# Kernel optimization log

Measured on AMD Instinct MI355X. Metric: run time of the kernel, lower is better.

The kernel has to match this reference:

```python
import math
import jax, jax.numpy as jnp
from jax import lax
import numpy as np


D_MODEL = 1024
BATCH = 8
SEQ = 4096
DEPTH = 1
DEC_BATCH = 2
DEC_SEQ = 8192

HEAD_DIM = 64
D_MIX = D_MODEL
D_A = D_MIX // 2
D_B = D_MIX - D_A
HA = D_A // HEAD_DIM
HKV_A = 2
G_A = HA // HKV_A
HB = D_B // (2 * HEAD_DIM)
WINDOW = 128
BLK = 128
N_BUCKETS = 32
HALF_BUCKETS = N_BUCKETS // 2
MAX_EXACT = HALF_BUCKETS // 2
MAX_DIST = 128
ALPHA = (2.0 * DEPTH) ** 0.25
BETA = (8.0 * DEPTH) ** -0.25
LN_EPS = 1e-5
SUBLN_EPS = 1e-5
NEG_INF = -1e30
SPLIT_SIZES = (D_A, HKV_A * HEAD_DIM, HKV_A * HEAD_DIM, D_A, D_B, D_B, D_B, D_B)
SPLIT_OFFSETS = tuple(int(v) for v in np.cumsum(SPLIT_SIZES)[:-1])
D_IN = int(sum(SPLIT_SIZES))


def t5_bucket(rel):
    sign = jnp.where(rel > 0, HALF_BUCKETS, 0)
    n = jnp.abs(rel)
    nf = jnp.maximum(n, 1).astype(jnp.float32)
    large = MAX_EXACT + (jnp.log(nf / MAX_EXACT) / math.log(MAX_DIST / MAX_EXACT)
                         * (HALF_BUCKETS - MAX_EXACT)).astype(jnp.int32)
    large = jnp.minimum(large, HALF_BUCKETS - 1)
    return (sign + jnp.where(n < MAX_EXACT, n, large)).astype(jnp.int32)


def layer_norm(x, g, b):
    xf = x.astype(jnp.float32)
    mu = jnp.mean(xf, -1, keepdims=True)
    var = jnp.mean(jnp.square(xf - mu), -1, keepdims=True)
    y = (xf - mu) * lax.rsqrt(var + LN_EPS) * g.astype(jnp.float32) + b.astype(jnp.float32)
    return y.astype(x.dtype)


def rms_norm(x, w):
    xf = x.astype(jnp.float32)
    y = xf * lax.rsqrt(jnp.mean(jnp.square(xf), -1, keepdims=True) + SUBLN_EPS) * w.astype(jnp.float32)
    return y.astype(x.dtype)


def window_gqa(q, k, v, sink, rel_bias):
    B, S, _ = q.shape
    NB = S // BLK
    qb = q.reshape(B, NB, BLK, HKV_A, G_A, HEAD_DIM)
    pad = ((0, 0), (WINDOW, WINDOW), (0, 0), (0, 0))
    kp = jnp.pad(k.reshape(B, S, HKV_A, HEAD_DIM), pad).reshape(B, NB + 2, BLK, HKV_A, HEAD_DIM)
    vp = jnp.pad(v.reshape(B, S, HKV_A, HEAD_DIM), pad).reshape(B, NB + 2, BLK, HKV_A, HEAD_DIM)
    kw = jnp.concatenate([kp[:, :-2], kp[:, 1:-1], kp[:, 2:]], axis=2)
    vw = jnp.concatenate([vp[:, :-2], vp[:, 1:-1], vp[:, 2:]], axis=2)
    a = jnp.arange(BLK, dtype=jnp.int32)[:, None]
    kk = jnp.arange(3 * BLK, dtype=jnp.int32)[None, :]
    rel = kk - BLK - a
    bias = rel_bias[:, :HA][t5_bucket(rel)].astype(jnp.float32)
    bias = bias.transpose(2, 0, 1).reshape(HKV_A, G_A, BLK, 3 * BLK)
    kpos = jnp.arange(NB, dtype=jnp.int32)[:, None, None] * BLK + kk[None] - BLK
    valid = (jnp.abs(rel) <= WINDOW)[None] & (kpos >= 0) & (kpos < S)
    logits = jnp.einsum('bnqhgd,bnkhd->bnhgqk', qb, kw).astype(jnp.float32) * (HEAD_DIM ** -0.5)
    logits = jnp.where(valid[None, :, None, None], logits + bias[None, None], NEG_INF)
    s = sink.reshape(HKV_A, G_A)[None, None, :, :, None, None].astype(jnp.float32)
    m = jnp.maximum(jnp.max(logits, -1, keepdims=True), s)
    e = jnp.exp(logits - m)
    p = e / (jnp.sum(e, -1, keepdims=True) + jnp.exp(s - m))
    o = jnp.einsum('bnhgqk,bnkhd->bnqhgd', p.astype(v.dtype), vw)
    return o.reshape(B, S, HA * HEAD_DIM)


def diff_attention(q, k, v, lq1, lk1, lq2, lk2, subln_w, rel_bias, lambda_init):
    B, S, _ = q.shape
    NB = S // BLK
    E = 2 * HEAD_DIM
    qh = q.reshape(B, NB, BLK, HB, 2, HEAD_DIM).transpose(1, 0, 2, 3, 4, 5)
    kh = k.reshape(B, S, HB, 2, HEAD_DIM)
    vh = v.reshape(B, S, HB, E)
    lam = (jnp.exp(jnp.sum(lq1.astype(jnp.float32) * lk1.astype(jnp.float32)))
           - jnp.exp(jnp.sum(lq2.astype(jnp.float32) * lk2.astype(jnp.float32))) + lambda_init)
    table = rel_bias[:, HA:].astype(jnp.float32)
    kpos = jnp.arange(S, dtype=jnp.int32)

    def block(args):
        qb, i = args
        qpos = i * BLK + jnp.arange(BLK, dtype=jnp.int32)
        bias = table[t5_bucket(kpos[None, :] - qpos[:, None])].transpose(2, 0, 1)
        logits = jnp.einsum('bqhmd,bkhmd->bhmqk', qb, kh).astype(jnp.float32) * (HEAD_DIM ** -0.5)
        p = jax.nn.softmax(logits + bias[None, :, None], axis=-1)
        w = p[:, :, 0] - lam * p[:, :, 1]
        return jnp.einsum('bhqk,bkhe->bqhe', w.astype(vh.dtype), vh)

    o = lax.map(block, (qh, jnp.arange(NB, dtype=jnp.int32)))
    o = o.transpose(1, 0, 2, 3, 4).reshape(B, S, HB, E)
    o = rms_norm(o, subln_w) * (1.0 - lambda_init)
    return o.reshape(B, S, HB * E)


def hybrid_layer(x, c, w_in, w_out, w_ada, b_ada, ln_g, ln_b, sink,
                 lq1, lk1, lq2, lk2, subln_w, rel_bias, lambda_init):
    mod = jax.nn.silu(c) @ w_ada + b_ada
    shift, scale, gate = jnp.split(mod, 3, axis=-1)
    u = x * (1.0 + scale[:, None]) + shift[:, None]
    proj = u @ w_in
    qa, ka, va, ga, qb, kb, vb, gb = jnp.split(proj, SPLIT_OFFSETS, axis=-1)
    oa = window_gqa(qa, ka, va, sink, rel_bias) * jax.nn.silu(ga)
    ob = diff_attention(qb, kb, vb, lq1, lk1, lq2, lk2, subln_w, rel_bias, lambda_init) * jax.nn.silu(gb)
    h = jnp.concatenate([oa, ob], axis=-1) @ w_out
    return layer_norm(ALPHA * x + gate[:, None] * h, ln_g, ln_b)


def setup_inputs(seed: int = 0) -> dict:
    key = jax.random.key(seed)
    ks = jax.random.split(key, 20)
    f32 = jnp.float32
    col_scale = np.ones((D_IN,), np.float32)
    off = np.concatenate([[0], np.cumsum(SPLIT_SIZES)])
    for idx in (2, 6):
        col_scale[off[idx]:off[idx + 1]] = BETA
    w_in = jax.random.normal(ks[4], (DEPTH, D_MODEL, D_IN), f32) * (D_MODEL ** -0.5) * jnp.asarray(col_scale)
    return {
        'x_prompt': jax.random.normal(ks[0], (BATCH, SEQ, D_MODEL), f32),
        'x_sample': jax.random.normal(ks[1], (DEC_BATCH, DEC_SEQ, D_MODEL), f32),
        'c_prompt': jax.random.normal(ks[2], (BATCH, D_MODEL), f32),
        'c_sample': jax.random.normal(ks[3], (DEC_BATCH, D_MODEL), f32),
        'w_in': w_in,
        'w_out': jax.random.normal(ks[5], (DEPTH, D_MIX, D_MODEL), f32) * (D_MIX ** -0.5) * BETA,
        'w_ada': jax.random.normal(ks[6], (DEPTH, D_MODEL, 3 * D_MODEL), f32) * (D_MODEL ** -0.5),
        'b_ada': jax.random.normal(ks[7], (DEPTH, 3 * D_MODEL), f32) * 0.02,
        'ln_g': 1.0 + 0.02 * jax.random.normal(ks[8], (DEPTH, D_MODEL), f32),
        'ln_b': 0.02 * jax.random.normal(ks[9], (DEPTH, D_MODEL), f32),
        'attn_sink': jax.random.normal(ks[10], (DEPTH, HA), f32),
        'lambda_q1': 0.1 * jax.random.normal(ks[11], (DEPTH, HEAD_DIM), f32),
        'lambda_k1': 0.1 * jax.random.normal(ks[12], (DEPTH, HEAD_DIM), f32),
        'lambda_q2': 0.1 * jax.random.normal(ks[13], (DEPTH, HEAD_DIM), f32),
        'lambda_k2': 0.1 * jax.random.normal(ks[14], (DEPTH, HEAD_DIM), f32),
        'subln_w': 1.0 + 0.02 * jax.random.normal(ks[15], (DEPTH, 2 * HEAD_DIM), f32),
        'rel_bias': 0.5 * jax.random.normal(ks[16], (N_BUCKETS, HA + HB), f32),
    }


def reference(x_prompt, x_sample, c_prompt, c_sample, w_in, w_out, w_ada, b_ada,
              ln_g, ln_b, attn_sink, lambda_q1, lambda_k1, lambda_q2, lambda_k2,
              subln_w, rel_bias):
    xp = x_prompt
    xs = x_sample
    for l in range(DEPTH):
        lambda_init = 0.8 - 0.6 * math.exp(-0.3 * l)
        xp = hybrid_layer(xp, c_prompt, w_in[l], w_out[l], w_ada[l], b_ada[l], ln_g[l], ln_b[l],
                          attn_sink[l], lambda_q1[l], lambda_k1[l], lambda_q2[l], lambda_k2[l],
                          subln_w[l], rel_bias, lambda_init)
        xs = hybrid_layer(xs, c_sample, w_in[l], w_out[l], w_ada[l], b_ada[l], ln_g[l], ln_b[l],
                          attn_sink[l], lambda_q1[l], lambda_k1[l], lambda_q2[l], lambda_k2[l],
                          subln_w[l], rel_bias, lambda_init)
    y_prompt = xp
    y_sample = xs
    return (y_prompt, y_sample)
```

## Files before the change

### kernel.hip

```cpp
#include <hip/hip_runtime.h>
#include <cstdio>
#include <cstdint>

#ifndef MK_N_LAUNCHES
#define MK_N_LAUNCHES 1
#endif
constexpr int N_LAUNCHES = MK_N_LAUNCHES;
constexpr int PER_PHASE = 6;

constexpr int DM = 1024, NTOK = 49152, NPROMPT = 32768, DIN = 3328, SEQ_P = 4096, SEQ_S = 8192;
constexpr float ALPHA = 1.189207115002721f;
constexpr float LN_EPS = 1e-5f, SUBLN_EPS = 1e-5f, LAMBDA_INIT = 0.2f;
__device__ __forceinline__ int tok_batch(int m) { return m < NPROMPT ? (m >> 12) : 8 + ((m - NPROMPT) >> 13); }
__device__ __forceinline__ int t5_bucket(int rel) {
    const int n = rel < 0 ? -rel : rel;
    const int b = n < 8 ? n : n < 12 ? 8 : n < 16 ? 9 : n < 23 ? 10 : n < 32 ? 11 : n < 46 ? 12 : n < 64 ? 13 : n < 91 ? 14 : 15;
    return b + (rel > 0 ? 16 : 0);
}
__device__ __forceinline__ float silu_f(float x) { return x * __builtin_amdgcn_rcpf(1.f + __builtin_amdgcn_exp2f(-1.4426950408889634f * x)); }

namespace pg8 {
#define PG8_LAS __attribute__((address_space(3)))
typedef unsigned short bf16_t;
typedef short bf16x8 __attribute__((ext_vector_type(8)));
typedef float f32x4 __attribute__((ext_vector_type(4)));
typedef unsigned u32x4 __attribute__((ext_vector_type(4)));
constexpr int BM = 256, BK = 64, HALF = 128, HTB = HALF * BK * 2  , STAGE_BYTES = 8 * HTB, NXCD = 8, WGM = 8;

__host__ __device__ __forceinline__ int lds_byte(int r, int c) { const int st = (r >> 4) * 2 + (c >> 5), rr = r & 15, cc = c & 31, ob = rr * 64 + cc * 2; return st * 1024 + (ob ^ (((ob >> 9) & 1) << 5)); }
__host__ __device__ __forceinline__ void stage_rc(int b, int& R, int& C) { const int st = b / 1024, sb = b % 1024, swz = sb ^ (((sb >> 9) & 1) << 5); R = (st >> 1) * 16 + swz / 64; C = (st & 1) * 32 + (swz % 64) / 2; }
__host__ __device__ __forceinline__ int perm32(int rho) { const int n = rho >> 4, i = rho & 15; return 8 * (i >> 2) + 4 * n + (i & 3); }

struct Unit { int pm, pn; };
struct Gemm { const bf16_t* A; const bf16_t* Bt; int M, N, K; };

struct StaticOrder {
    int nM, nN, nwg, G, c;
    __host__ __device__ void init(int M, int N, int G_, int c_) { nM = M / BM; nN = N / BM; nwg = nM * nN; G = G_; c = c_; }
    __host__ __device__ bool next(int i, Unit& u) const {
        const long L = (long)i * G + c; if (L >= nwg) return false;
        int wgid = (int)L; { const int q = nwg / NXCD, r = nwg % NXCD, xcd = wgid % NXCD, off = wgid / NXCD; wgid = (xcd < r ? xcd * (q + 1) : r * (q + 1) + (xcd - r) * q) + off; }
        const int nig = WGM * nN, gid = wgid / nig, fm = gid * WGM, gsz = (nM - fm) < WGM ? (nM - fm) : WGM;
        u.pm = fm + ((wgid % nig) % gsz); u.pn = (wgid % nig) / gsz; return true;
    }
    __device__ __forceinline__ void a_ready(const Unit&) const {}
    __device__ __forceinline__ void done(const Unit&) const {}
};

__device__ __forceinline__ unsigned cvt_pk_bf16(float lo, float hi) { unsigned r; asm volatile("v_cvt_pk_bf16_f32 %0, %1, %2" : "=v"(r) : "v"(lo), "v"(hi)); return r; }
struct EpiProj {
    static constexpr bool PERM = true, AFTER_DRAIN = false;
    bf16_t* O; int ldc;
    __device__ __forceinline__ void operator()(const f32x4 (&acc)[2][2][4][2], const Unit& u, int wr, int wc, int fr, int fq) const {
        const int row0 = u.pm * BM + wr * 64 + fr, col0 = u.pn * BM + wc * 32 + 8 * fq;
        const bool act = (u.pn == 3 || u.pn == 4 || u.pn == 11 || u.pn == 12);
#pragma unroll
        for (int ai = 0; ai < 2; ++ai)
#pragma unroll
            for (int m = 0; m < 4; ++m) { bf16_t* rowp = O + (size_t)(row0 + ai * HALF + m * 16) * ldc + col0;
#pragma unroll
                for (int bj = 0; bj < 2; ++bj) { f32x4 v0 = acc[ai][bj][m][0], v1 = acc[ai][bj][m][1];
                    if (act) { v0 = (f32x4){silu_f(v0[0]), silu_f(v0[1]), silu_f(v0[2]), silu_f(v0[3])}; v1 = (f32x4){silu_f(v1[0]), silu_f(v1[1]), silu_f(v1[2]), silu_f(v1[3])}; }
                    u32x4 w; w.x = cvt_pk_bf16(v0[0], v0[1]); w.y = cvt_pk_bf16(v0[2], v0[3]); w.z = cvt_pk_bf16(v1[0], v1[1]); w.w = cvt_pk_bf16(v1[2], v1[3]);
                    *(u32x4*)(rowp + bj * HALF) = w; } }
    }
};
struct EpiResid {
    static constexpr bool PERM = false, AFTER_DRAIN = false;
    const float* xp; const float* xs; const float* mod; float* out;
    __device__ __forceinline__ void operator()(const f32x4 (&acc)[2][2][4][2], const Unit& u, int wr, int wc, int fr, int fq) const {
        const int rowt = u.pm * BM; const int b = tok_batch(rowt);
        const float* gate = mod + b * 3072 + 2048;
        const float* xb = rowt < NPROMPT ? xp + (size_t)rowt * DM : xs + (size_t)(rowt - NPROMPT) * DM;
        const int col0 = u.pn * BM + wc * 32 + 4 * fq;
        f32x4 gv[2][2];
#pragma unroll
        for (int bj = 0; bj < 2; ++bj)
#pragma unroll
            for (int n = 0; n < 2; ++n) gv[bj][n] = *(const f32x4*)(gate + col0 + bj * HALF + n * 16);
#pragma unroll
        for (int ai = 0; ai < 2; ++ai)
#pragma unroll
            for (int m = 0; m < 4; ++m) { const int r = ai * HALF + wr * 64 + m * 16 + fr; const size_t off = (size_t)r * DM + col0;
#pragma unroll
                for (int bj = 0; bj < 2; ++bj)
#pragma unroll
                    for (int n = 0; n < 2; ++n) { const f32x4 xv = *(const f32x4*)(xb + off + bj * HALF + n * 16);
                        *(f32x4*)(out + (size_t)rowt * DM + off + bj * HALF + n * 16) = xv * ALPHA + gv[bj][n] * acc[ai][bj][m][n]; }
                if (m & 1) asm volatile("" ::: "memory"); }
    }
};

template <class Epi, class Sched, bool ALIGN_EPI = false, bool SP2 = false>
__device__ __forceinline__ void gemm_phase(PG8_LAS unsigned char* lds, const Gemm g, const Sched& S, const Epi& E) {
    const int tid = threadIdx.x, wid = __builtin_amdgcn_readfirstlane(tid >> 6), lane = tid & 63, wr = wid >> 2, wc = wid & 3, fr = lane & 15, fq = lane >> 4;
    const int K = g.K, nt = K / BK;
    unsigned voffA[2], voffB[2];
#pragma unroll
    for (int i = 0; i < 2; ++i) { int R, C; stage_rc(tid * 16 + i * 8192, R, C); const int Rb = Epi::PERM ? ((R & ~31) + perm32(R & 31)) : R;
        voffA[i] = (unsigned)(R * K + C) * 2u; voffB[i] = (unsigned)(Rb * K + C) * 2u; }
    const size_t kstep = (size_t)(BK * 2);
    const size_t hstep = (size_t)HALF * K * 2;
    const size_t tstep = 2 * hstep;
    const unsigned ldsw = (unsigned)wid * 1024u;
    const int aoff = lds_byte(wr * 64 + fr, fq * 8), boff = lds_byte(wc * 32 + fr, fq * 8);
#define PG8_SA(b, h) (((b) * 2 + (h)) * HTB)
#define PG8_SB(b, h) ((4 + (b) * 2 + (h)) * HTB)
#define PG8_STAGE(bufoff, gbase, voff) do { _Pragma("unroll") for (int _i = 0; _i < 2; ++_i) \
        __builtin_amdgcn_global_load_lds((const unsigned*)((const char*)(gbase) + (voff)[_i]), (PG8_LAS unsigned*)(lds + (bufoff) + ldsw + _i * 8192), 16, 0, 0); } while (0)
#define PG8_LDA(dst, b, h) do { _Pragma("unroll") for (int m = 0; m < 4; ++m) _Pragma("unroll") for (int k = 0; k < 2; ++k) dst[m][k] = *(const PG8_LAS bf16x8*)(lds + PG8_SA(b, h) + aoff + m * 2048 + k * 1024); } while (0)
#define PG8_LDB(dst, b, h) do { _Pragma("unroll") for (int n = 0; n < 2; ++n) _Pragma("unroll") for (int k = 0; k < 2; ++k) dst[n][k] = *(const PG8_LAS bf16x8*)(lds + PG8_SB(b, h) + boff + n * 2048 + k * 1024); } while (0)
#define PG8_MMA(ai, bj, At, Bt) do { __builtin_amdgcn_s_setprio(1); _Pragma("unroll") for (int m = 0; m < 4; ++m) _Pragma("unroll") for (int n = 0; n < 2; ++n) _Pragma("unroll") for (int k = 0; k < 2; ++k) \
        acc[ai][bj][m][n] = __builtin_amdgcn_mfma_f32_16x16x32_bf16(Bt[n][k], At[m][k], acc[ai][bj][m][n], 0, 0, 0); __builtin_amdgcn_s_setprio(0); } while (0)
#define PG8_WAIT_V(n) asm volatile("s_waitcnt vmcnt(" #n ")" ::: "memory")
#define PG8_WAIT_L(n) asm volatile("s_waitcnt lgkmcnt(" #n ")" ::: "memory")
#define PG8_BAR __builtin_amdgcn_s_barrier()
#define PG8_SCHED __builtin_amdgcn_sched_barrier(0)
    Unit cur, nxt; int ui = 0;
    if (!S.next(0, cur)) return;
    f32x4 acc[2][2][4][2];
#pragma unroll
    for (int a = 0; a < 2; ++a)
#pragma unroll
        for (int b = 0; b < 2; ++b)
#pragma unroll
            for (int m = 0; m < 4; ++m)
#pragma unroll
                for (int n = 0; n < 2; ++n) acc[a][b][m][n] = (f32x4){0.f, 0.f, 0.f, 0.f};
    bf16x8 At[4][2], B0[2][2], B1[2][2];
    const char* cA = (const char*)g.A + (size_t)cur.pm * tstep; const char* cB = (const char*)g.Bt + (size_t)cur.pn * tstep;
    S.a_ready(cur);
    if constexpr (SP2) {
        PG8_STAGE(PG8_SB(0, 0), cB, voffB); PG8_STAGE(PG8_SB(0, 1), cB + hstep, voffB); PG8_STAGE(PG8_SA(0, 0), cA, voffA); PG8_STAGE(PG8_SA(0, 1), cA + hstep, voffA);
        if (wr == 1) PG8_BAR;
        PG8_WAIT_V(2); PG8_BAR;
        PG8_STAGE(PG8_SB(1, 0), cB + kstep, voffB); PG8_STAGE(PG8_SA(1, 0), cA + kstep, voffA); PG8_STAGE(PG8_SB(1, 1), cB + hstep + kstep, voffB);
        PG8_WAIT_V(6); PG8_BAR;
    } else {
        PG8_STAGE(PG8_SB(0, 0), cB, voffB); PG8_STAGE(PG8_SA(0, 0), cA, voffA); PG8_STAGE(PG8_SB(0, 1), cB + hstep, voffB); PG8_STAGE(PG8_SA(0, 1), cA + hstep, voffA);
        if (wr == 1) PG8_BAR;
        PG8_WAIT_V(4); PG8_BAR;
        PG8_STAGE(PG8_SB(1, 0), cB + kstep, voffB); PG8_STAGE(PG8_SA(1, 0), cA + kstep, voffA); PG8_STAGE(PG8_SB(1, 1), cB + hstep + kstep, voffB);
        PG8_WAIT_V(6); PG8_BAR;
    }
    for (;;) {
        const bool has_next = S.next(ui + 1, nxt);
        const char* nA = has_next ? (const char*)g.A + (size_t)nxt.pm * tstep : cA; const char* nB = has_next ? (const char*)g.Bt + (size_t)nxt.pn * tstep : cB;
        for (int t = 0; t < nt; t += 2) {
            const bool last = (t == nt - 2);
            const char* a1 = cA + (size_t)(t + 1) * kstep;
            const char* a2 = last ? nA : cA + (size_t)(t + 2) * kstep; const char* b2 = last ? nB : cB + (size_t)(t + 2) * kstep;
            const char* a3 = a2 + kstep; const char* b3 = b2 + kstep;
            if (last && has_next) S.a_ready(nxt);
            if constexpr (SP2) {
            PG8_LDB(B0, 0, 0); PG8_LDB(B1, 0, 1); PG8_SCHED; PG8_LDA(At, 0, 0); PG8_STAGE(PG8_SA(1, 1), a1 + hstep, voffA);
            PG8_WAIT_V(8); PG8_WAIT_L(0); PG8_BAR; PG8_MMA(0, 0, At, B0); PG8_MMA(0, 1, At, B1); PG8_BAR; PG8_SCHED;
            PG8_LDA(At, 0, 1); PG8_STAGE(PG8_SB(0, 0), b2, voffB); PG8_STAGE(PG8_SB(0, 1), b2 + hstep, voffB); PG8_STAGE(PG8_SA(0, 0), a2, voffA);
            PG8_WAIT_V(8); PG8_WAIT_L(0); PG8_BAR; PG8_MMA(1, 0, At, B0); PG8_MMA(1, 1, At, B1); PG8_BAR; PG8_SCHED;
            PG8_LDB(B0, 1, 0); PG8_LDB(B1, 1, 1); PG8_SCHED; PG8_LDA(At, 1, 0); PG8_STAGE(PG8_SA(0, 1), a2 + hstep, voffA);
            PG8_WAIT_V(8); PG8_WAIT_L(0); PG8_BAR; PG8_MMA(0, 0, At, B0); PG8_MMA(0, 1, At, B1); PG8_BAR; PG8_SCHED;
            PG8_LDA(At, 1, 1); PG8_STAGE(PG8_SB(1, 0), b3, voffB); PG8_STAGE(PG8_SB(1, 1), b3 + hstep, voffB); PG8_STAGE(PG8_SA(1, 0), a3, voffA);
            PG8_WAIT_V(8); PG8_WAIT_L(0); PG8_BAR; PG8_MMA(1, 0, At, B0); PG8_MMA(1, 1, At, B1); PG8_BAR; PG8_SCHED;
            } else {
            PG8_LDB(B0, 0, 0); PG8_SCHED; PG8_LDA(At, 0, 0); PG8_STAGE(PG8_SA(1, 1), a1 + hstep, voffA);
            PG8_WAIT_L(8); PG8_BAR; PG8_WAIT_L(0); PG8_MMA(0, 0, At, B0); PG8_BAR; PG8_SCHED;
            PG8_LDB(B1, 0, 1); PG8_STAGE(PG8_SB(0, 0), b2, voffB);
            PG8_BAR; PG8_WAIT_L(0); PG8_MMA(0, 1, At, B1); PG8_BAR;
            PG8_LDA(At, 0, 1); PG8_STAGE(PG8_SA(0, 0), a2, voffA);
            PG8_BAR; PG8_WAIT_L(0); PG8_MMA(1, 0, At, B0); PG8_BAR; PG8_SCHED;
            PG8_STAGE(PG8_SB(0, 1), b2 + hstep, voffB);
            PG8_WAIT_V(6); PG8_BAR; PG8_MMA(1, 1, At, B1); PG8_BAR;
            PG8_LDB(B0, 1, 0); PG8_SCHED; PG8_LDA(At, 1, 0); PG8_STAGE(PG8_SA(0, 1), a2 + hstep, voffA);
            PG8_WAIT_L(8); PG8_BAR; PG8_WAIT_L(0); PG8_MMA(0, 0, At, B0); PG8_BAR; PG8_SCHED;
            PG8_LDB(B1, 1, 1); PG8_STAGE(PG8_SB(1, 0), b3, voffB);
            PG8_BAR; PG8_WAIT_L(0); PG8_MMA(0, 1, At, B1); PG8_BAR;
            PG8_LDA(At, 1, 1); PG8_STAGE(PG8_SA(1, 0), a3, voffA);
            PG8_BAR; PG8_WAIT_L(0); PG8_MMA(1, 0, At, B0); PG8_BAR; PG8_SCHED;
            PG8_STAGE(PG8_SB(1, 1), b3 + hstep, voffB);
            PG8_WAIT_V(6); PG8_BAR; PG8_MMA(1, 1, At, B1); PG8_BAR;
            }
        }
        if constexpr (ALIGN_EPI) { if (wr == 0) PG8_BAR; }
        if constexpr (!Epi::AFTER_DRAIN) { E(acc, cur, wr, wc, fr, fq); S.done(cur); }
        if (!has_next) break;
#pragma unroll
        for (int a = 0; a < 2; ++a)
#pragma unroll
            for (int b = 0; b < 2; ++b)
#pragma unroll
                for (int m = 0; m < 4; ++m)
#pragma unroll
                    for (int n = 0; n < 2; ++n) acc[a][b][m][n] = (f32x4){0.f, 0.f, 0.f, 0.f};
        cur = nxt; cA = nA; cB = nB; ++ui;
        if constexpr (ALIGN_EPI) { if (wr == 1) PG8_BAR; }
    }
    PG8_WAIT_V(0);
    if constexpr (!ALIGN_EPI) { if (wr == 0) PG8_BAR; }
    PG8_BAR;
    if constexpr (Epi::AFTER_DRAIN) { E.fused(acc, cur, wr, wc, fr, fq, lds, wid, lane); S.done(cur); }
#undef PG8_SA
#undef PG8_SB
#undef PG8_STAGE
#undef PG8_LDA
#undef PG8_LDB
#undef PG8_MMA
#undef PG8_WAIT_V
#undef PG8_WAIT_L
#undef PG8_BAR
#undef PG8_SCHED
}
}
#ifndef PG8_SP2
#define PG8_SP2 true
#endif
#ifndef PG8_ALIGN
#define PG8_ALIGN true
#endif
namespace att {
typedef unsigned short bf16;
using bf16x8 = __attribute__((ext_vector_type(8))) short;
using s16x4  = __attribute__((ext_vector_type(4))) short;
using f32x16 = __attribute__((ext_vector_type(16))) float;
using u32x4  = __attribute__((ext_vector_type(4))) unsigned;
constexpr int KVBLK = 64, LDP = DIN;
constexpr float SCALE = 0.125f, C = SCALE * 1.4426950408889634f, THRR = 8.f / SCALE;
constexpr int L_V = 0, L_K = 32768, L_WS = 65536, L_TAB = 67584, L_END = 75776;
#define SBAR() __builtin_amdgcn_sched_barrier(0)
__device__ __forceinline__ int crow(int r, int hi) { return (r & 3) + 8 * (r >> 2) + 4 * hi; }
__device__ __forceinline__ unsigned cvtpk(float lo, float hi) { unsigned r; asm volatile("v_cvt_pk_bf16_f32 %0, %1, %2" : "=v"(r) : "v"(lo), "v"(hi)); return r; }
__device__ __forceinline__ float bf2f(bf16 v) { return __uint_as_float((unsigned)v << 16); }
__device__ __forceinline__ bf16 f2bf(float f) { unsigned u = __float_as_uint(f); return (bf16)((u + 0x7fffu + ((u >> 16) & 1u)) >> 16); }
template <int KW> __device__ __forceinline__ int kswz(int row, int colB) { return row * (KW * 2) + (colB ^ ((row & 7) << 4)); }
template <int NCB> __device__ __forceinline__ int v_st(int k, int c) { const int kk = (k & ~0xC) | ((k & 4) << 1) | ((k & 8) >> 1); return ((kk >> 3) * NCB + (c >> 5)) * 512 + ((kk & 7) * 32 + (c & 31)) * 2; }
__device__ __forceinline__ int v_rd_base(int lane) { return ((lane & 3) << 3) | (((lane >> 2) & 3) << 6) | (((lane >> 4) & 1) << 5) | (((lane >> 5) & 1) << 8); }
template <int NCB> constexpr int v_rd_off(int d0, int ks, int half) { return ((2 * ks + half) * NCB + d0) * 512; }
template <int OFF> __device__ __forceinline__ s16x4 tr_read(int vb) { s16x4 r; asm volatile("ds_read_b64_tr_b16 %0, %1 offset:%2" : "=&v"(r) : "v"(vb), "i"(OFF) : "memory"); return r; }

__device__ __forceinline__ void partialSM(f32x16& p0, f32x16& p1, float& m_reg, float& mn, float& alpha, float cb) {
  float pmax = p0[0];
#pragma unroll
  for (int r = 1; r < 16; ++r) pmax = fmaxf(pmax, p0[r]);
#pragma unroll
  for (int r = 0; r < 16; ++r) pmax = fmaxf(pmax, p1[r]);
  { auto rr = __builtin_amdgcn_permlane32_swap(__float_as_uint(pmax), __float_as_uint(pmax), false, false);
    pmax = fmaxf(__uint_as_float(rr[0]), __uint_as_float(rr[1])); }
  pmax += cb;
  if (__builtin_expect(__all(pmax - m_reg <= THRR), 1)) { mn = m_reg; alpha = 1.f; }
  else { mn = fmaxf(m_reg, pmax); alpha = __builtin_amdgcn_exp2f((m_reg - mn) * C); m_reg = mn; }
  const float mnC = (cb - mn) * C;
#pragma unroll
  for (int r = 0; r < 16; ++r) p0[r] = fmaf(p0[r], C, mnC);
#pragma unroll
  for (int r = 0; r < 16; ++r) p1[r] = fmaf(p1[r], C, mnC);
#pragma unroll
  for (int r = 0; r < 16; ++r) p0[r] = __builtin_amdgcn_exp2f(p0[r]);
}
__device__ __forceinline__ void finishSM(f32x16& p0, f32x16& p1, float alpha, float& l_reg, bf16x8& pa0, bf16x8& pa1, bf16x8& pa2, bf16x8& pa3) {
#pragma unroll
  for (int r = 0; r < 16; ++r) p1[r] = __builtin_amdgcn_exp2f(p1[r]);
  float ps = 0;
#pragma unroll
  for (int r = 0; r < 16; ++r) ps += p0[r];
#pragma unroll
  for (int r = 0; r < 16; ++r) ps += p1[r];
  { auto rr = __builtin_amdgcn_permlane32_swap(__float_as_uint(ps), __float_as_uint(ps), false, false);
    ps = __uint_as_float(rr[0]) + __uint_as_float(rr[1]); }
  l_reg = l_reg * alpha + ps;
#define PK4(P, BASE, OUT) do { unsigned a0 = cvtpk(P[BASE + 0], P[BASE + 1]), a1 = cvtpk(P[BASE + 2], P[BASE + 3]);   \
    unsigned b0 = cvtpk(P[BASE + 4], P[BASE + 5]), b1 = cvtpk(P[BASE + 6], P[BASE + 7]);                              \
    auto r0 = __builtin_amdgcn_permlane32_swap(a0, b0, false, false); auto r1 = __builtin_amdgcn_permlane32_swap(a1, b1, false, false); \
    u32x4 w = {r0[0], r1[0], r0[1], r1[1]}; OUT = *reinterpret_cast<bf16x8*>(&w); } while (0)
  PK4(p0, 0, pa0); PK4(p0, 8, pa1); PK4(p1, 0, pa2); PK4(p1, 8, pa3);
#undef PK4
}
template <int KW> __device__ __forceinline__ void qkt(f32x16& p0, f32x16& p1, const char* Ks, const bf16x8* qr, int r32, int hi, int kq) {
  p0 = f32x16{}; p1 = f32x16{};
#pragma unroll
  for (int d0 = 0; d0 < 4; ++d0) { const int cb = (kq + d0 * 16 + hi * 8) * 2;
    const bf16x8 b0 = *reinterpret_cast<const bf16x8*>(Ks + kswz<KW>(r32, cb));
    const bf16x8 b1 = *reinterpret_cast<const bf16x8*>(Ks + kswz<KW>(32 + r32, cb));
    p0 = __builtin_amdgcn_mfma_f32_32x32x16_bf16(b0, qr[d0], p0, 0, 0, 0);
    p1 = __builtin_amdgcn_mfma_f32_32x32x16_bf16(b1, qr[d0], p1, 0, 0, 0); }
}
__device__ __forceinline__ void add_bias(f32x16& p0, f32x16& p1, const float* tab, int base) {
#pragma unroll
  for (int r = 0; r < 16; ++r) { const int o = (r & 3) + 8 * (r >> 2); p0[r] += tab[base + o]; p1[r] += tab[base + o + 32]; }
}
template <int D0, int NCB> __device__ __forceinline__ void pv_one(f32x16& od, int vb, bf16x8 pa0, bf16x8 pa1, bf16x8 pa2, bf16x8 pa3) {
  const s16x4 l0 = tr_read<v_rd_off<NCB>(D0, 0, 0)>(vb), h0 = tr_read<v_rd_off<NCB>(D0, 0, 1)>(vb), l1 = tr_read<v_rd_off<NCB>(D0, 1, 0)>(vb), h1 = tr_read<v_rd_off<NCB>(D0, 1, 1)>(vb);
  const s16x4 l2 = tr_read<v_rd_off<NCB>(D0, 2, 0)>(vb), h2 = tr_read<v_rd_off<NCB>(D0, 2, 1)>(vb), l3 = tr_read<v_rd_off<NCB>(D0, 3, 0)>(vb), h3 = tr_read<v_rd_off<NCB>(D0, 3, 1)>(vb);
  asm volatile("s_waitcnt lgkmcnt(0)" ::: "memory"); SBAR();
#define PK(L, H) (bf16x8){L[0], L[1], L[2], L[3], H[0], H[1], H[2], H[3]}
  od = __builtin_amdgcn_mfma_f32_32x32x16_bf16(pa0, PK(l0, h0), od, 0, 0, 0);
  od = __builtin_amdgcn_mfma_f32_32x32x16_bf16(pa1, PK(l1, h1), od, 0, 0, 0);
  od = __builtin_amdgcn_mfma_f32_32x32x16_bf16(pa2, PK(l2, h2), od, 0, 0, 0);
  od = __builtin_amdgcn_mfma_f32_32x32x16_bf16(pa3, PK(l3, h3), od, 0, 0, 0);
#undef PK
}
template <int NCB> __device__ __forceinline__ void pv_all(f32x16* o, int vb, bf16x8 pa0, bf16x8 pa1, bf16x8 pa2, bf16x8 pa3) {
  pv_one<0, NCB>(o[0], vb, pa0, pa1, pa2, pa3); pv_one<1, NCB>(o[1], vb, pa0, pa1, pa2, pa3);
  if constexpr (NCB == 4) { pv_one<2, NCB>(o[2], vb, pa0, pa1, pa2, pa3); pv_one<3, NCB>(o[3], vb, pa0, pa1, pa2, pa3); }
}
struct Consts { const float* rel_bias; const float* sink; const float* lq1; const float* lk1; const float* lq2; const float* lk2; const float* subw; };

template <int MODE>
__device__ __forceinline__ void attn_unit(const bf16* __restrict__ P, bf16* __restrict__ CC, const Consts& cs, long rowbase, int S, int q0, int kt0, int NT, int hd, char* lds) {
  constexpr int DV = MODE == 0 ? 128 : 64, KW = MODE == 0 ? 128 : 64, NCB = DV / 32, NLD = MODE == 0 ? 2 : 1;
  constexpr int SHM_V = KVBLK * DV * 2, SHM_K = KVBLK * KW * 2;
  const int tid = threadIdx.x, lane = tid & 63, r32 = lane & 31, hi = lane >> 5;
  const int wid = __builtin_amdgcn_readfirstlane(tid >> 6), msel = wid >> 2, rg = wid & 3;
  char* V_lds = lds + L_V; char* K_lds = lds + L_K;
  float* wsf = (float*)(lds + L_WS) + wid * 64; float* li_l = wsf; float* al_l = wsf + 32;
  float* tabw = (float*)(lds + L_TAB);
  int qcol, kcol, vcol, gcol, ocol, kq, bcol;
  if constexpr (MODE == 0) { qcol = 1280 + hd * 128 + msel * 64; kcol = 1792 + hd * 128; vcol = 2304 + hd * 128; gcol = 2816 + hd * 128; ocol = 512 + hd * 128; kq = msel * 64; bcol = 8 + hd; }
  else { const int kvh = hd >> 1, qh = kvh * 4 + (hd & 1) * 2 + msel; qcol = qh * 64; kcol = 512 + kvh * 64; vcol = 640 + kvh * 64; gcol = 768 + qh * 64; ocol = qh * 64; kq = 0; bcol = qh; }
  if constexpr (MODE == 0) {
    for (int i = tid; i < 1024; i += 512) tabw[i] = 8.f * cs.rel_bias[t5_bucket(i - 512) * 12 + 8 + hd];
  } else {
    const int qh0 = (hd >> 1) * 4 + (hd & 1) * 2;
    for (int i = tid; i < 2048; i += 512) { const int rel = (i & 1023) - 512; const int a = rel < 0 ? -rel : rel;
      tabw[i] = a <= 128 ? 8.f * cs.rel_bias[t5_bucket(rel) * 12 + qh0 + (i >> 10)] : -1e30f; }
  }
  const float* tab = tabw + (MODE == 1 ? msel * 1024 : 0);
  float cLo = 0.f, cHi = 0.f;
  if constexpr (MODE == 0) { cLo = 8.f * cs.rel_bias[15 * 12 + bcol]; cHi = 8.f * cs.rel_bias[31 * 12 + bcol]; }
  float m_reg = -1e30f, l_reg = 0.f;
  if constexpr (MODE == 1) { m_reg = 8.f * cs.sink[bcol]; l_reg = 1.f; }
  f32x16 o[NCB];
#pragma unroll
  for (int d = 0; d < NCB; ++d) o[d] = f32x16{};
  bf16x8 qr[4];
  const int qw = q0 + rg * 32;
  const bf16* Qw = P + (size_t)(rowbase + qw + r32) * LDP + qcol + hi * 8;
#pragma unroll
  for (int d0 = 0; d0 < 4; ++d0) qr[d0] = *reinterpret_cast<const bf16x8*>(Qw + d0 * 16);
  const int sr = MODE == 0 ? (tid >> 4) : (tid >> 3), sc = MODE == 0 ? (tid & 15) * 8 : (tid & 7) * 8;
  const int kbase = kt0 * KVBLK;
  const bf16* Kg = P + (size_t)(rowbase + kbase + sr) * LDP + kcol + sc;
  const bf16* Vg = P + (size_t)(rowbase + kbase + sr) * LDP + vcol + sc;
  const int vst0 = v_st<NCB>(sr, sc), vst1 = v_st<NCB>(32 + sr, sc), kst0 = kswz<KW>(sr, sc * 2), kst1 = kswz<KW>(32 + sr, sc * 2);
  const int vb0 = (int)(uintptr_t)V_lds + v_rd_base(lane);
  struct { bf16x8 vs0, vs1, ks0, ks1; } sr_[2];
#define SLOAD(i, t) do { const size_t o_ = (size_t)(t) * KVBLK * LDP; sr_[i].vs0 = *reinterpret_cast<const bf16x8*>(Vg + o_); sr_[i].ks0 = *reinterpret_cast<const bf16x8*>(Kg + o_); \
    if constexpr (NLD == 2) { sr_[i].vs1 = *reinterpret_cast<const bf16x8*>(Vg + o_ + 32 * LDP); sr_[i].ks1 = *reinterpret_cast<const bf16x8*>(Kg + o_ + 32 * LDP); } } while (0)
#define SWRITE(b, i) do { *(bf16x8*)(V_lds + (b) * SHM_V + vst0) = sr_[i].vs0; *(bf16x8*)(K_lds + (b) * SHM_K + kst0) = sr_[i].ks0; \
    if constexpr (NLD == 2) { *(bf16x8*)(V_lds + (b) * SHM_V + vst1) = sr_[i].vs1; *(bf16x8*)(K_lds + (b) * SHM_K + kst1) = sr_[i].ks1; } } while (0)
#define SWAIT() do { if constexpr (NLD == 2) asm volatile("s_waitcnt vmcnt(4)" ::: "memory"); else asm volatile("s_waitcnt vmcnt(2)" ::: "memory"); } while (0)
#define RESC(a) do { if (__any((a) < 1.f)) { if (hi == 0) al_l[r32] = (a); asm volatile("s_waitcnt lgkmcnt(0)" ::: "memory"); \
    _Pragma("unroll") for (int d = 0; d < NCB; ++d) _Pragma("unroll") for (int r = 0; r < 16; ++r) o[d][r] *= al_l[crow(r, hi)]; } } while (0)
#define BIAS(P0, P1, t, CB) do { const int k0_ = kbase + (t) * KVBLK; \
    if (MODE == 1 || (k0_ > qw - 154 && k0_ < qw + 122)) { add_bias(P0, P1, tab, k0_ - qw - r32 + 4 * hi + 512); CB = 0.f; } \
    else CB = (k0_ < qw) ? cLo : cHi; } while (0)
  f32x16 pA0, pA1, pB0, pB1; float mnA, mnB, alA, alB, cbA, cbB; bf16x8 pa0, pa1, pa2, pa3;
  constexpr int SE = 0, SO = 1;
  SLOAD(SE, 0); asm volatile("s_waitcnt vmcnt(0)" ::: "memory"); SWRITE(0, SE); __syncthreads();
  qkt<KW>(pA0, pA1, K_lds, qr, r32, hi, kq); BIAS(pA0, pA1, 0, cbA); partialSM(pA0, pA1, m_reg, mnA, alA, cbA);
  SLOAD(SO, 1); if (2 < NT) SLOAD(SE, 2);
  SWAIT(); SWRITE(1, SO); __syncthreads();
  for (int j = 1; j + 1 < NT; j += 2) {
    SBAR(); qkt<KW>(pB0, pB1, K_lds + SHM_K, qr, r32, hi, kq);
    finishSM(pA0, pA1, alA, l_reg, pa0, pa1, pa2, pa3); SBAR();
    SLOAD(SO, j + 2); SBAR();
    pv_all<NCB>(o, vb0, pa0, pa1, pa2, pa3); BIAS(pB0, pB1, j, cbB); partialSM(pB0, pB1, m_reg, mnB, alB, cbB);
    __syncthreads(); SWAIT(); SWRITE(0, SE);
    RESC(alB); __syncthreads();
    SBAR(); qkt<KW>(pA0, pA1, K_lds, qr, r32, hi, kq);
    finishSM(pB0, pB1, alB, l_reg, pa0, pa1, pa2, pa3); SBAR();
    if (j + 3 < NT) SLOAD(SE, j + 3); SBAR();
    pv_all<NCB>(o, vb0 + SHM_V, pa0, pa1, pa2, pa3); BIAS(pA0, pA1, j + 1, cbA); partialSM(pA0, pA1, m_reg, mnA, alA, cbA);
    __syncthreads(); SWAIT(); SWRITE(1, SO);
    RESC(alA); __syncthreads();
  }
  SBAR(); qkt<KW>(pB0, pB1, K_lds + SHM_K, qr, r32, hi, kq);
  finishSM(pA0, pA1, alA, l_reg, pa0, pa1, pa2, pa3); SBAR();
  pv_all<NCB>(o, vb0, pa0, pa1, pa2, pa3); BIAS(pB0, pB1, NT - 1, cbB); partialSM(pB0, pB1, m_reg, mnB, alB, cbB);
  __syncthreads(); RESC(alB);
  finishSM(pB0, pB1, alB, l_reg, pa0, pa1, pa2, pa3); SBAR();
  pv_all<NCB>(o, vb0 + SHM_V, pa0, pa1, pa2, pa3);
  if (hi == 0) li_l[r32] = l_reg; asm volatile("s_waitcnt lgkmcnt(0)" ::: "memory");
  float rli[16];
#pragma unroll
  for (int r = 0; r < 16; ++r) rli[r] = __builtin_amdgcn_rcpf(li_l[crow(r, hi)]);
  const size_t trow = (size_t)(rowbase + qw);
  if constexpr (MODE == 1) {
#pragma unroll
    for (int r = 0; r < 16; ++r) { const size_t row = trow + crow(r, hi);
#pragma unroll
      for (int d0 = 0; d0 < NCB; ++d0) { const int col = d0 * 32 + r32; const float g = bf2f(P[row * LDP + gcol + col]); CC[row * DM + ocol + col] = f2bf(o[d0][r] * rli[r] * g); } }
    __syncthreads();
  } else {
    float* X = (float*)lds;
    __syncthreads();
    if (msel == 1) {
#pragma unroll
      for (int r = 0; r < 16; ++r)
#pragma unroll
        for (int d0 = 0; d0 < NCB; ++d0) X[(rg * 32 + crow(r, hi)) * 128 + d0 * 32 + r32] = o[d0][r] * rli[r];
    }
    float s1 = cs.lq1[lane] * cs.lk1[lane], s2 = cs.lq2[lane] * cs.lk2[lane];
#pragma unroll
    for (int of = 1; of < 64; of <<= 1) { s1 += __shfl_xor(s1, of); s2 += __shfl_xor(s2, of); }
    const float lam = __expf(s1) - __expf(s2) + LAMBDA_INIT;
    __syncthreads();
    if (msel == 0) {
      float rn[16];
#pragma unroll
      for (int r = 0; r < 16; ++r) { float ss = 0.f;
#pragma unroll
        for (int d0 = 0; d0 < NCB; ++d0) { const float d = o[d0][r] * rli[r] - lam * X[(rg * 32 + crow(r, hi)) * 128 + d0 * 32 + r32]; o[d0][r] = d; ss += d * d; }
        ss += __shfl_xor(ss, 1); ss += __shfl_xor(ss, 2); ss += __shfl_xor(ss, 4); ss += __shfl_xor(ss, 8); ss += __shfl_xor(ss, 16);
        rn[r] = __builtin_amdgcn_rsqf(ss * (1.f / 128.f) + SUBLN_EPS) * (1.f - LAMBDA_INIT); }
      float sw[NCB];
#pragma unroll
      for (int d0 = 0; d0 < NCB; ++d0) sw[d0] = cs.subw[d0 * 32 + r32];
#pragma unroll
      for (int r = 0; r < 16; ++r) { const size_t row = trow + crow(r, hi);
#pragma unroll
        for (int d0 = 0; d0 < NCB; ++d0) { const int col = d0 * 32 + r32; const float g = bf2f(P[row * LDP + gcol + col]); CC[row * DM + ocol + col] = f2bf(o[d0][r] * rn[r] * sw[d0] * g); } }
    }
    __syncthreads();
  }
#undef SLOAD
#undef SWRITE
#undef SWAIT
#undef RESC
#undef BIAS
}
#undef SBAR
}

constexpr int NWAVES = 8;
constexpr size_t MiB = 1u << 20;
constexpr size_t WS_CTL = 0, CTL_ZERO_BYTES = 1 * MiB;
constexpr size_t WS_WIN = 2 * MiB;
constexpr size_t WS_WOUT = 9 * MiB;
constexpr size_t WS_MOD = 11 * MiB;
constexpr size_t WS_U = 16 * MiB;
constexpr size_t WS_PROJ = 112 * MiB;
constexpr size_t WS_END = 424 * MiB;
constexpr int CW_TMO = 0, CW_CODE = 1, CW_BAR = 4096;
constexpr int RING_OFF = 0, RING_BYTES = 131072;
constexpr int LDSCTL_OFF = RING_BYTES, MISC_OFF = LDSCTL_OFF + 320;
constexpr int LDS_BYTES = 147456;
static_assert(att::L_END <= RING_BYTES, "attention scratch inside the ring");

#define GAS __attribute__((address_space(1)))
#define LAS __attribute__((address_space(3)))
typedef unsigned short bf16;
typedef unsigned v4u __attribute__((ext_vector_type(4)));
typedef float f32x4 __attribute__((ext_vector_type(4)));
typedef GAS unsigned gu32;
#define RLX_AGENT __ATOMIC_RELAXED, __HIP_MEMORY_SCOPE_AGENT
#define LDS_WAIT() asm volatile("s_waitcnt lgkmcnt(0)" ::: "memory")
#define VM_WAIT() asm volatile("s_waitcnt vmcnt(0)" ::: "memory")
__device__ __forceinline__ unsigned f2bf(float f) { unsigned u = __builtin_bit_cast(unsigned, f); return (u + 0x7fffu + ((u >> 16) & 1u)) >> 16; }
__device__ __forceinline__ unsigned pk2(float lo, float hi) { return f2bf(lo) | (f2bf(hi) << 16); }

#define XB_TMO      128
#define XB_XCNT(j)  (256  + 64 * (j))
#define XB_XSUB(j)  (1280 + 64 * (j))
#define XB_XGEN(j)  (2304 + 64 * (j))
#define XB_TOP      3328
#define XB_TOPGEN   3392
#define XCD_BAR_WORDS 3456
#define XB_SPIN_CAP (1u << 18)

__device__ __forceinline__ unsigned xb_ld(unsigned* p)              { return __hip_atomic_load(p, __ATOMIC_RELAXED, __HIP_MEMORY_SCOPE_AGENT); }
__device__ __forceinline__ unsigned xb_add(unsigned* p, unsigned v) { return __hip_atomic_fetch_add(p, v, __ATOMIC_RELAXED, __HIP_MEMORY_SCOPE_AGENT); }
__device__ __forceinline__ unsigned xb_xcc_id() { return (unsigned)__builtin_amdgcn_s_getreg((3 << 11) | 20) & 0xFu; }
#define XB_SPIN(cond, bar) do { unsigned _sp = 0; while (cond) { __builtin_amdgcn_s_sleep(1); \
    if ((++_sp & 255u) == 0u) { if (xb_ld(&(bar)[XB_TMO])) break; if (_sp > XB_SPIN_CAP) { atomicAdd(&(bar)[XB_TMO], 1u); break; } } } } while (0)

struct XcdBarrier {
    unsigned* bar; unsigned x;
    volatile LAS unsigned* st;
};

__device__ __forceinline__ XcdBarrier xcd_barrier_post(unsigned* bar, volatile LAS unsigned* st) {
    XcdBarrier b; b.bar = bar; b.x = xb_xcc_id(); b.st = st;
    if (threadIdx.x == 0) (void)xb_add(&bar[XB_XCNT(b.x)], 1u);
    return b;
}
__device__ __forceinline__ void xcd_barrier_complete(unsigned* bar, unsigned x, unsigned& nloc, unsigned& nx) {
    const unsigned G = gridDim.x * gridDim.y * gridDim.z;
    unsigned sum, cnt, mine, sp = 0u;
    for (;;) {
        sum = 0u; cnt = 0u; mine = 0u;
#pragma unroll
        for (unsigned j = 0; j < 16; ++j) { const unsigned c = xb_ld(&bar[XB_XCNT(j)]); sum += c; cnt += (c > 0u) ? 1u : 0u; mine = (j == x) ? c : mine; }
        if (sum == G) break;
        __builtin_amdgcn_s_sleep(1);
        if ((++sp & 255u) == 0u) { if (xb_ld(&bar[XB_TMO])) break; if (sp > XB_SPIN_CAP) { atomicAdd(&bar[XB_TMO], 1u); break; } }
    }
    nloc = mine > 0u ? mine : 1u; nx = cnt > 0u ? cnt : 1u;
}

__device__ __forceinline__ void xcd_barrier(const XcdBarrier& b) {
    asm volatile("s_waitcnt vmcnt(0)" ::: "memory");
    __syncthreads();
    if (threadIdx.x == 0) {
        unsigned* bar = b.bar;
        __builtin_amdgcn_s_waitcnt(0);
        unsigned nloc = b.st[0], nx = b.st[1];
        if (nloc == 0u) { xcd_barrier_complete(bar, b.x, nloc, nx); b.st[0] = nloc; b.st[1] = nx; }
        const unsigned old = xb_add(&bar[XB_XSUB(b.x)], 1u);
        const unsigned gen = old / nloc;
        if (old + 1u == (gen + 1u) * nloc) {
            __builtin_amdgcn_fence(__ATOMIC_RELEASE, "agent");
            asm volatile("s_waitcnt vmcnt(0)" ::: "memory");
            const unsigned og = xb_add(&bar[XB_TOP], 1u);
            const unsigned tg = og / nx;
            if (og + 1u == (tg + 1u) * nx) xb_add(&bar[XB_TOPGEN], 1u);
            else XB_SPIN(xb_ld(&bar[XB_TOPGEN]) == tg, bar);
            __builtin_amdgcn_fence(__ATOMIC_ACQUIRE, "agent");
            xb_add(&bar[XB_XGEN(b.x)], 1u);
            asm volatile("s_waitcnt vmcnt(0)" ::: "memory");
        } else {
            XB_SPIN(xb_ld(&bar[XB_XGEN(b.x)]) == gen, bar);
            __builtin_amdgcn_fence(__ATOMIC_ACQUIRE, "agent");
            asm volatile("s_waitcnt vmcnt(0)" ::: "memory");
        }
    }
    __syncthreads();
}
struct Frame {
    LAS unsigned char* lds;
    volatile LAS unsigned* MISC;
    gu32* ctl;
    int tid, lane, wave;
    int vcu, G;
    const float *xp, *xs, *cp, *cs, *w_in, *w_out, *w_ada, *b_ada, *ln_g, *ln_b;
    float* out;
    bf16 *Win_t, *Wout_t, *U, *PROJ;
    float* MOD;
};
__device__ __forceinline__ float wave_sum(float v) {
#pragma unroll
    for (int o = 1; o < 64; o <<= 1) v += __shfl_xor(v, o);
    return v;
}
__device__ __forceinline__ void p0_transpose_item(const float* W, int K, int N, bf16* WT, int row_off, LAS float* scr, int item, int lane) {
    const int nblk = N / 32, kb = item / nblk, nb = item % nblk, k0 = 64 * kb, n0 = 32 * nb;
#pragma unroll 8
    for (int i = 0; i < 32; ++i) { const int kk = 2 * i + (lane >> 5); scr[kk * 33 + (lane & 31)] = W[(size_t)(k0 + kk) * N + n0 + (lane & 31)]; }
    LDS_WAIT(); asm volatile("" ::: "memory");
    const int c = lane & 7;
#pragma unroll
    for (int j = 0; j < 4; ++j) { const int n = (lane >> 3) + 8 * j; const LAS float* s = scr + (8 * c) * 33 + n;
        v4u o; o.x = pk2(s[0 * 33], s[1 * 33]); o.y = pk2(s[2 * 33], s[3 * 33]); o.z = pk2(s[4 * 33], s[5 * 33]); o.w = pk2(s[6 * 33], s[7 * 33]);
        *(GAS v4u*)(WT + (size_t)(row_off + n0 + n) * K + k0 + 8 * c) = o; }
    LDS_WAIT(); asm volatile("" ::: "memory");
}
__device__ __forceinline__ void p0_prologue(Frame& F) {
    LAS float* scr = (LAS float*)(F.lds + RING_OFF + F.wave * 16384);
    const int gw = F.vcu * NWAVES + F.wave, NGW = F.G * NWAVES;
    constexpr int I_IN = (DM / 64) * (DIN / 32), I_OUT = (DM / 64) * (DM / 32);
    for (int it = gw; it < I_IN + I_OUT; it += NGW) {
        if (it < I_IN) p0_transpose_item(F.w_in, DM, DIN, F.Win_t, 0, scr, it, F.lane);
        else p0_transpose_item(F.w_out, DM, DM, F.Wout_t, 0, scr, it - I_IN, F.lane);
    }
    __syncthreads();
    constexpr int NITEM = 3072 / 16;
    if (F.vcu * NWAVES < NITEM) {
        LAS float* sc = (LAS float*)(F.lds + RING_OFF);
        for (int i = F.tid; i < 12 * 1024; i += NWAVES * 64) { const int k = i / 12, b = i - k * 12; float v = 0.f;
            if (b < 8) v = silu_f(F.cp[b * 1024 + k]); else if (b < 10) v = silu_f(F.cs[(b - 8) * 1024 + k]);
            sc[i] = v; }
        __syncthreads();
        for (int it = gw; it < NITEM; it += NGW) {
            const int n0 = it * 16, col = F.lane & 15, kg = F.lane >> 4;
            float acc[12];
#pragma unroll
            for (int b = 0; b < 12; ++b) acc[b] = 0.f;
#pragma unroll 4
            for (int i = 0; i < 256; ++i) { const int k = 4 * i + kg; const float w = F.w_ada[(size_t)k * 3072 + n0 + col];
                const f32x4 s0 = *(const LAS f32x4*)(sc + k * 12), s1 = *(const LAS f32x4*)(sc + k * 12 + 4), s2 = *(const LAS f32x4*)(sc + k * 12 + 8);
                acc[0] += s0[0] * w; acc[1] += s0[1] * w; acc[2] += s0[2] * w; acc[3] += s0[3] * w; acc[4] += s1[0] * w; acc[5] += s1[1] * w;
                acc[6] += s1[2] * w; acc[7] += s1[3] * w; acc[8] += s2[0] * w; acc[9] += s2[1] * w; }
#pragma unroll
            for (int b = 0; b < 10; ++b) { acc[b] += __shfl_xor(acc[b], 16); acc[b] += __shfl_xor(acc[b], 32); }
            if (F.lane < 16) { const int n = n0 + F.lane; const float add = F.b_ada[n] + ((n >= 1024 && n < 2048) ? 1.f : 0.f);
#pragma unroll
                for (int b = 0; b < 10; ++b) F.MOD[b * 3072 + n] = acc[b] + add; }
        }
    }
}
__device__ __forceinline__ void p1_modulate(Frame& F) {
    const int gw = F.vcu * NWAVES + F.wave, NGW = F.G * NWAVES;
    for (int m = gw; m < NTOK; m += NGW) {
        const int b = tok_batch(m);
        const float* xrow = m < NPROMPT ? F.xp + (size_t)m * DM : F.xs + (size_t)(m - NPROMPT) * DM;
        const GAS f32x4* xr = (const GAS f32x4*)xrow + F.lane;
        const GAS f32x4* sh = (const GAS f32x4*)(F.MOD + b * 3072) + F.lane; const GAS f32x4* scl = (const GAS f32x4*)(F.MOD + b * 3072 + 1024) + F.lane;
        GAS unsigned long long* o8 = (GAS unsigned long long*)(F.U + (size_t)m * DM) + F.lane;
#pragma unroll
        for (int j = 0; j < 4; ++j) { const f32x4 v = xr[64 * j] * scl[64 * j] + sh[64 * j];
            o8[64 * j] = (unsigned long long)pk2(v.x, v.y) | ((unsigned long long)pk2(v.z, v.w) << 32); }
    }
}
__device__ __forceinline__ void p5_layernorm(Frame& F) {
    const int gw = F.vcu * NWAVES + F.wave, NGW = F.G * NWAVES;
    f32x4 gg[4], bb[4];
#pragma unroll
    for (int j = 0; j < 4; ++j) { gg[j] = ((const GAS f32x4*)F.ln_g)[F.lane + 64 * j]; bb[j] = ((const GAS f32x4*)F.ln_b)[F.lane + 64 * j]; }
    for (int m = gw; m < NTOK; m += NGW) {
        GAS f32x4* p = (GAS f32x4*)(F.out + (size_t)m * DM) + F.lane;
        f32x4 v[4]; float s = 0.f;
#pragma unroll
        for (int j = 0; j < 4; ++j) { v[j] = p[64 * j]; s += (v[j].x + v[j].y) + (v[j].z + v[j].w); }
        const float mean = wave_sum(s) * (1.f / DM); float s2 = 0.f;
#pragma unroll
        for (int j = 0; j < 4; ++j) { v[j] = v[j] - mean; s2 += (v[j].x * v[j].x + v[j].y * v[j].y) + (v[j].z * v[j].z + v[j].w * v[j].w); }
        const float rstd = 1.f / sqrtf(wave_sum(s2) * (1.f / DM) + LN_EPS);
#pragma unroll
        for (int j = 0; j < 4; ++j) p[64 * j] = v[j] * rstd * gg[j] + bb[j];
    }
}

struct Args { const float* in[17]; float* out; unsigned char* ws; int ph_lo, ph_hi, li, pad; };
__global__ void __launch_bounds__(NWAVES * 64, 2) mega_fwd(Args args) {
    extern __shared__ __attribute__((aligned(16))) unsigned char lds[];
    Frame F;
    F.lds = (LAS unsigned char*)lds;
    F.MISC = (volatile LAS unsigned*)(F.lds + MISC_OFF);
    F.tid = threadIdx.x; F.lane = F.tid & 63; F.wave = __builtin_amdgcn_readfirstlane(F.tid >> 6);
    F.G = gridDim.x; { const int bx = blockIdx.x; F.vcu = (F.G % 8 == 0) ? (bx % 8) * (F.G / 8) + bx / 8 : bx; }
#define GRID_BAR(seam) do { if (N_LAUNCHES == PER_PHASE) { if (F.tid == 0) __hip_atomic_store(F.ctl + CW_TMO, 0xBADBA0u | (unsigned)(seam), RLX_AGENT); } \
    else { xcd_barrier(bar); } } while (0)
    unsigned char* ws = args.ws;
    F.ctl = (gu32*)(ws + WS_CTL);
    F.xp = args.in[0]; F.xs = args.in[1]; F.cp = args.in[2]; F.cs = args.in[3]; F.w_in = args.in[4]; F.w_out = args.in[5]; F.w_ada = args.in[6]; F.b_ada = args.in[7];
    F.ln_g = args.in[8]; F.ln_b = args.in[9]; F.out = args.out;
    F.Win_t = (bf16*)(ws + WS_WIN); F.Wout_t = (bf16*)(ws + WS_WOUT); F.U = (bf16*)(ws + WS_U); F.PROJ = (bf16*)(ws + WS_PROJ); F.MOD = (float*)(ws + WS_MOD);
    for (int u = F.tid; u < (LDS_BYTES - LDSCTL_OFF) / 4; u += NWAVES * 64) ((LAS unsigned*)(F.lds + LDSCTL_OFF))[u] = 0u;
    __syncthreads();
    XcdBarrier bar; bar.bar = (unsigned*)(F.ctl + CW_BAR); bar.x = 0; bar.st = nullptr;
    if (N_LAUNCHES != PER_PHASE) bar = xcd_barrier_post((unsigned*)(F.ctl + CW_BAR), F.MISC + 8);
    const int lo = args.ph_lo, hi = args.ph_hi;
#define IN(k) (lo <= (k) && (k) < hi)
#define BOTH(k) (IN(k) && IN((k) + 1))
    if (IN(0)) { p0_prologue(F); if (BOTH(0)) GRID_BAR(0); }
    if (IN(1)) { p1_modulate(F); if (BOTH(1)) GRID_BAR(1); }
    if (IN(2)) {
        pg8::Gemm g{F.U, F.Win_t, NTOK, DIN, DM}; pg8::StaticOrder S; S.init(NTOK, DIN, F.G, (int)blockIdx.x);
        pg8::EpiProj E{F.PROJ, DIN};
        pg8::gemm_phase<pg8::EpiProj, pg8::StaticOrder, PG8_ALIGN, PG8_SP2>(F.lds + RING_OFF, g, S, E);
        if (BOTH(2)) GRID_BAR(2);
    }
    if (IN(3)) {
        const att::Consts cs{args.in[16], args.in[10], args.in[11], args.in[12], args.in[13], args.in[14], args.in[15]};
        const att::bf16* P = (const att::bf16*)F.PROJ; att::bf16* CC = (att::bf16*)F.U;
        char* al = (char*)lds + RING_OFF;
        for (int s = F.vcu; s < 512; s += F.G) {
            const int v = s & 255, bh = v >> 5, qt = (v & 31) + 32 * (s >> 8);
            att::attn_unit<0>(P, CC, cs, (long)NPROMPT + (long)(bh >> 2) * SEQ_S, SEQ_S, qt * 128, 0, SEQ_S / 64, bh & 3, al);
        }
        for (int s = F.vcu; s < 1024; s += F.G) {
            const int v = s & 255, bh = (v >> 5) * 4 + (s >> 8), qt = v & 31;
            att::attn_unit<0>(P, CC, cs, (long)(bh >> 2) * SEQ_P, SEQ_P, qt * 128, 0, SEQ_P / 64, bh & 3, al);
        }
        for (int s = F.vcu; s < 1536; s += F.G) {
            const int v = s & 255, uid = v * 6 + (s >> 8), blk = uid >> 2, hd = uid & 3;
            long rowbase; int S, qb;
            if (blk < 256) { rowbase = (long)(blk >> 5) * SEQ_P; S = SEQ_P; qb = blk & 31; }
            else { const int bb = blk - 256; rowbase = (long)NPROMPT + (long)(bb >> 6) * SEQ_S; S = SEQ_S; qb = bb & 63; }
            const int q0 = qb * 128, klo = q0 - 128 < 0 ? 0 : q0 - 128, khi = q0 + 256 > S ? S : q0 + 256;
            att::attn_unit<1>(P, CC, cs, rowbase, S, q0, klo / 64, (khi - klo) / 64, hd, al);
        }
        if (BOTH(3)) GRID_BAR(3);
    }
    if (IN(4)) {
        pg8::Gemm g{F.U, F.Wout_t, NTOK, DM, DM}; pg8::StaticOrder S; S.init(NTOK, DM, F.G, (int)blockIdx.x);
        pg8::EpiResid E{F.xp, F.xs, F.MOD, F.out};
        pg8::gemm_phase<pg8::EpiResid, pg8::StaticOrder, PG8_ALIGN, PG8_SP2>(F.lds + RING_OFF, g, S, E);
        if (BOTH(4)) GRID_BAR(4);
    }
    if (IN(5)) { p5_layernorm(F); }
#undef IN
#undef BOTH
}

extern "C" void kernel_launch(void* const* d_in, const int* in_sizes, int n_in, void* d_out, int out_size, void* d_ws, size_t ws_size, hipStream_t stream) {
    static int grid = 0;
    if (grid == 0) {
        if (n_in != 17 || out_size != NTOK * DM || ws_size < WS_END) { fprintf(stderr, "kernel_launch: unexpected shapes (n_in %d out %d ws %zu); nothing launched\n", n_in, out_size, ws_size); grid = -1; return; }
        int dev = 0, cus = 0, per_cu = 0;
        if (hipGetDevice(&dev) != hipSuccess || hipDeviceGetAttribute(&cus, hipDeviceAttributeMultiprocessorCount, dev) != hipSuccess) { fprintf(stderr, "kernel_launch: device query failed\n"); grid = -1; return; }
        if (hipFuncSetAttribute((const void*)mega_fwd, hipFuncAttributeMaxDynamicSharedMemorySize, LDS_BYTES) != hipSuccess) { fprintf(stderr, "kernel_launch: hipFuncSetAttribute failed\n"); grid = -1; return; }
        if (hipOccupancyMaxActiveBlocksPerMultiprocessor(&per_cu, (const void*)mega_fwd, NWAVES * 64, LDS_BYTES) != hipSuccess || per_cu < 1)
            fprintf(stderr, "kernel_launch: note: occupancy query reports %d workgroups per CU\n", per_cu);
        (void)hipGetLastError();
        grid = cus;
    }
    if (grid < 0) return;
    if (hipMemsetAsync((char*)d_ws + WS_CTL, 0, CTL_ZERO_BYTES, stream) != hipSuccess) { fprintf(stderr, "kernel_launch: hipMemsetAsync failed\n"); return; }
    Args a{};
    for (int i = 0; i < 17; ++i) a.in[i] = (const float*)d_in[i];
    a.out = (float*)d_out; a.ws = (unsigned char*)d_ws;
    for (int li = 0; li < N_LAUNCHES; ++li) {
        a.ph_lo = (N_LAUNCHES == PER_PHASE) ? li : 0; a.ph_hi = (N_LAUNCHES == PER_PHASE) ? li + 1 : PER_PHASE; a.li = li;
        hipLaunchKernelGGL(mega_fwd, dim3(grid), dim3(NWAVES * 64), LDS_BYTES, stream, a);
        const hipError_t le = hipPeekAtLastError();
        if (le != hipSuccess) { fprintf(stderr, "kernel_launch: launch %d failed: %s\n", li, hipGetErrorName(le)); break; }
    }
}
```

Baseline: 1.774 ms.

## Fold softmax scale into projection epilogue and restructure attention, modulate and layernorm

The projection GEMM epilogue now multiplies the Q columns by scale*log2e, so attention works directly in the exp2 domain and its accumulator starts from a bias-minus-max value instead of zero. The attention inner loop is rewritten with separate K and V double-buffer slots, a new LDS layout, a wider K swizzle and a fixed-reference max scheme. The modulate and layernorm phases now handle four rows per wave to overlap more loads, and the w_ada unroll goes from 4 to 32. An opaque threadIdx helper is added to limit compiler rematerialisation. Together these aim to cut per-tile softmax ALU work and memory latency, at the cost of higher register pressure and some numerical risk from the changed max-tracking scheme.

```diff
diff --git a/kernel.hip b/kernel.hip
--- a/kernel.hip
+++ b/kernel.hip
@@ -17,6 +17,7 @@
     const int b = n < 8 ? n : n < 12 ? 8 : n < 16 ? 9 : n < 23 ? 10 : n < 32 ? 11 : n < 46 ? 12 : n < 64 ? 13 : n < 91 ? 14 : 15;
     return b + (rel > 0 ? 16 : 0);
 }
+__device__ __forceinline__ int fresh_tid() { int t = threadIdx.x; asm volatile("" : "+v"(t)); return t; }
 __device__ __forceinline__ float silu_f(float x) { return x * __builtin_amdgcn_rcpf(1.f + __builtin_amdgcn_exp2f(-1.4426950408889634f * x)); }
 
 namespace pg8 {
@@ -50,10 +51,11 @@
 __device__ __forceinline__ unsigned cvt_pk_bf16(float lo, float hi) { unsigned r; asm volatile("v_cvt_pk_bf16_f32 %0, %1, %2" : "=v"(r) : "v"(lo), "v"(hi)); return r; }
 struct EpiProj {
     static constexpr bool PERM = true, AFTER_DRAIN = false;
-    bf16_t* O; int ldc;
+    bf16_t* O; int ldc; float qscale;
     __device__ __forceinline__ void operator()(const f32x4 (&acc)[2][2][4][2], const Unit& u, int wr, int wc, int fr, int fq) const {
         const int row0 = u.pm * BM + wr * 64 + fr, col0 = u.pn * BM + wc * 32 + 8 * fq;
         const bool act = (u.pn == 3 || u.pn == 4 || u.pn == 11 || u.pn == 12);
+        const float sc = (u.pn == 0 || u.pn == 1 || u.pn == 5 || u.pn == 6) ? qscale : 1.f;
 #pragma unroll
         for (int ai = 0; ai < 2; ++ai)
 #pragma unroll
@@ -61,6 +63,7 @@
 #pragma unroll
                 for (int bj = 0; bj < 2; ++bj) { f32x4 v0 = acc[ai][bj][m][0], v1 = acc[ai][bj][m][1];
                     if (act) { v0 = (f32x4){silu_f(v0[0]), silu_f(v0[1]), silu_f(v0[2]), silu_f(v0[3])}; v1 = (f32x4){silu_f(v1[0]), silu_f(v1[1]), silu_f(v1[2]), silu_f(v1[3])}; }
+                    v0 = v0 * sc; v1 = v1 * sc;
                     u32x4 w; w.x = cvt_pk_bf16(v0[0], v0[1]); w.y = cvt_pk_bf16(v0[2], v0[3]); w.z = cvt_pk_bf16(v1[0], v1[1]); w.w = cvt_pk_bf16(v1[2], v1[3]);
                     *(u32x4*)(rowp + bj * HALF) = w; } }
     }
@@ -93,7 +96,7 @@
 
 template <class Epi, class Sched, bool ALIGN_EPI = false, bool SP2 = false>
 __device__ __forceinline__ void gemm_phase(PG8_LAS unsigned char* lds, const Gemm g, const Sched& S, const Epi& E) {
-    const int tid = threadIdx.x, wid = __builtin_amdgcn_readfirstlane(tid >> 6), lane = tid & 63, wr = wid >> 2, wc = wid & 3, fr = lane & 15, fq = lane >> 4;
+    const int tid = fresh_tid(), wid = __builtin_amdgcn_readfirstlane(tid >> 6), lane = tid & 63, wr = wid >> 2, wc = wid & 3, fr = lane & 15, fq = lane >> 4;
     const int K = g.K, nt = K / BK;
     unsigned voffA[2], voffB[2];
 #pragma unroll
@@ -223,110 +226,57 @@
 using f32x16 = __attribute__((ext_vector_type(16))) float;
 using u32x4  = __attribute__((ext_vector_type(4))) unsigned;
 constexpr int KVBLK = 64, LDP = DIN;
-constexpr float SCALE = 0.125f, C = SCALE * 1.4426950408889634f, THRR = 8.f / SCALE;
-constexpr int L_V = 0, L_K = 32768, L_WS = 65536, L_TAB = 67584, L_END = 75776;
-#define SBAR() __builtin_amdgcn_sched_barrier(0)
+constexpr float LOG2E = 1.4426950408889634f;
+constexpr float QSCALE = 0.125f * LOG2E;
+constexpr float THR2 = 8.f * LOG2E;
+constexpr int NSLOT = 2, SLOTB = 16384;
+constexpr int L_TAB = 0, L_WS = 8192, L_K = 10240, L_V = L_K + NSLOT * SLOTB, L_END = L_V + NSLOT * SLOTB;
 __device__ __forceinline__ int crow(int r, int hi) { return (r & 3) + 8 * (r >> 2) + 4 * hi; }
-__device__ __forceinline__ unsigned cvtpk(float lo, float hi) { unsigned r; asm volatile("v_cvt_pk_bf16_f32 %0, %1, %2" : "=v"(r) : "v"(lo), "v"(hi)); return r; }
 __device__ __forceinline__ float bf2f(bf16 v) { return __uint_as_float((unsigned)v << 16); }
 __device__ __forceinline__ bf16 f2bf(float f) { unsigned u = __float_as_uint(f); return (bf16)((u + 0x7fffu + ((u >> 16) & 1u)) >> 16); }
-template <int KW> __device__ __forceinline__ int kswz(int row, int colB) { return row * (KW * 2) + (colB ^ ((row & 7) << 4)); }
+template <int KW> __device__ __forceinline__ int kswz(int row, int colB) { return row * (KW * 2) + (colB ^ ((row & (KW == 128 ? 15 : 7)) << 4)); }
 template <int NCB> __device__ __forceinline__ int v_st(int k, int c) { const int kk = (k & ~0xC) | ((k & 4) << 1) | ((k & 8) >> 1); return ((kk >> 3) * NCB + (c >> 5)) * 512 + ((kk & 7) * 32 + (c & 31)) * 2; }
 __device__ __forceinline__ int v_rd_base(int lane) { return ((lane & 3) << 3) | (((lane >> 2) & 3) << 6) | (((lane >> 4) & 1) << 5) | (((lane >> 5) & 1) << 8); }
 template <int NCB> constexpr int v_rd_off(int d0, int ks, int half) { return ((2 * ks + half) * NCB + d0) * 512; }
-template <int OFF> __device__ __forceinline__ s16x4 tr_read(int vb) { s16x4 r; asm volatile("ds_read_b64_tr_b16 %0, %1 offset:%2" : "=&v"(r) : "v"(vb), "i"(OFF) : "memory"); return r; }
-
-__device__ __forceinline__ void partialSM(f32x16& p0, f32x16& p1, float& m_reg, float& mn, float& alpha, float cb) {
-  float pmax = p0[0];
-#pragma unroll
-  for (int r = 1; r < 16; ++r) pmax = fmaxf(pmax, p0[r]);
-#pragma unroll
-  for (int r = 0; r < 16; ++r) pmax = fmaxf(pmax, p1[r]);
-  { auto rr = __builtin_amdgcn_permlane32_swap(__float_as_uint(pmax), __float_as_uint(pmax), false, false);
-    pmax = fmaxf(__uint_as_float(rr[0]), __uint_as_float(rr[1])); }
-  pmax += cb;
-  if (__builtin_expect(__all(pmax - m_reg <= THRR), 1)) { mn = m_reg; alpha = 1.f; }
-  else { mn = fmaxf(m_reg, pmax); alpha = __builtin_amdgcn_exp2f((m_reg - mn) * C); m_reg = mn; }
-  const float mnC = (cb - mn) * C;
-#pragma unroll
-  for (int r = 0; r < 16; ++r) p0[r] = fmaf(p0[r], C, mnC);
-#pragma unroll
-  for (int r = 0; r < 16; ++r) p1[r] = fmaf(p1[r], C, mnC);
-#pragma unroll
-  for (int r = 0; r < 16; ++r) p0[r] = __builtin_amdgcn_exp2f(p0[r]);
-}
-__device__ __forceinline__ void finishSM(f32x16& p0, f32x16& p1, float alpha, float& l_reg, bf16x8& pa0, bf16x8& pa1, bf16x8& pa2, bf16x8& pa3) {
-#pragma unroll
-  for (int r = 0; r < 16; ++r) p1[r] = __builtin_amdgcn_exp2f(p1[r]);
-  float ps = 0;
-#pragma unroll
-  for (int r = 0; r < 16; ++r) ps += p0[r];
-#pragma unroll
-  for (int r = 0; r < 16; ++r) ps += p1[r];
-  { auto rr = __builtin_amdgcn_permlane32_swap(__float_as_uint(ps), __float_as_uint(ps), false, false);
-    ps = __uint_as_float(rr[0]) + __uint_as_float(rr[1]); }
-  l_reg = l_reg * alpha + ps;
-#define PK4(P, BASE, OUT) do { unsigned a0 = cvtpk(P[BASE + 0], P[BASE + 1]), a1 = cvtpk(P[BASE + 2], P[BASE + 3]);   \
-    unsigned b0 = cvtpk(P[BASE + 4], P[BASE + 5]), b1 = cvtpk(P[BASE + 6], P[BASE + 7]);                              \
+typedef __attribute__((address_space(3))) const char* lds_cptr;
+typedef __attribute__((address_space(3))) char* lds_ptr;
+typedef __attribute__((address_space(3))) float* lds_fptr;
+typedef short v4i16_t __attribute__((ext_vector_type(4)));
+__device__ __forceinline__ s16x4 vtr(lds_cptr p) { return __builtin_bit_cast(s16x4, __builtin_amdgcn_ds_read_tr16_b64_v4i16((__attribute__((address_space(3))) v4i16_t*)p)); }
+typedef float f32x2_t __attribute__((ext_vector_type(2))); typedef __bf16 bf16x2_t __attribute__((ext_vector_type(2)));
+__device__ __forceinline__ unsigned cvtpk_s(float lo, float hi) { f32x2_t v = {lo, hi}; bf16x2_t b = __builtin_convertvector(v, bf16x2_t); return __builtin_bit_cast(unsigned, b); }
+#define PK4(P, BASE, OUT) do { unsigned a0 = cvtpk_s(P[BASE + 0], P[BASE + 1]), a1 = cvtpk_s(P[BASE + 2], P[BASE + 3]);   \
+    unsigned b0 = cvtpk_s(P[BASE + 4], P[BASE + 5]), b1 = cvtpk_s(P[BASE + 6], P[BASE + 7]);                              \
     auto r0 = __builtin_amdgcn_permlane32_swap(a0, b0, false, false); auto r1 = __builtin_amdgcn_permlane32_swap(a1, b1, false, false); \
     u32x4 w = {r0[0], r1[0], r0[1], r1[1]}; OUT = *reinterpret_cast<bf16x8*>(&w); } while (0)
-  PK4(p0, 0, pa0); PK4(p0, 8, pa1); PK4(p1, 0, pa2); PK4(p1, 8, pa3);
-#undef PK4
-}
-template <int KW> __device__ __forceinline__ void qkt(f32x16& p0, f32x16& p1, const char* Ks, const bf16x8* qr, int r32, int hi, int kq) {
-  p0 = f32x16{}; p1 = f32x16{};
-#pragma unroll
-  for (int d0 = 0; d0 < 4; ++d0) { const int cb = (kq + d0 * 16 + hi * 8) * 2;
-    const bf16x8 b0 = *reinterpret_cast<const bf16x8*>(Ks + kswz<KW>(r32, cb));
-    const bf16x8 b1 = *reinterpret_cast<const bf16x8*>(Ks + kswz<KW>(32 + r32, cb));
-    p0 = __builtin_amdgcn_mfma_f32_32x32x16_bf16(b0, qr[d0], p0, 0, 0, 0);
-    p1 = __builtin_amdgcn_mfma_f32_32x32x16_bf16(b1, qr[d0], p1, 0, 0, 0); }
-}
-__device__ __forceinline__ void add_bias(f32x16& p0, f32x16& p1, const float* tab, int base) {
-#pragma unroll
-  for (int r = 0; r < 16; ++r) { const int o = (r & 3) + 8 * (r >> 2); p0[r] += tab[base + o]; p1[r] += tab[base + o + 32]; }
-}
-template <int D0, int NCB> __device__ __forceinline__ void pv_one(f32x16& od, int vb, bf16x8 pa0, bf16x8 pa1, bf16x8 pa2, bf16x8 pa3) {
-  const s16x4 l0 = tr_read<v_rd_off<NCB>(D0, 0, 0)>(vb), h0 = tr_read<v_rd_off<NCB>(D0, 0, 1)>(vb), l1 = tr_read<v_rd_off<NCB>(D0, 1, 0)>(vb), h1 = tr_read<v_rd_off<NCB>(D0, 1, 1)>(vb);
-  const s16x4 l2 = tr_read<v_rd_off<NCB>(D0, 2, 0)>(vb), h2 = tr_read<v_rd_off<NCB>(D0, 2, 1)>(vb), l3 = tr_read<v_rd_off<NCB>(D0, 3, 0)>(vb), h3 = tr_read<v_rd_off<NCB>(D0, 3, 1)>(vb);
-  asm volatile("s_waitcnt lgkmcnt(0)" ::: "memory"); SBAR();
-#define PK(L, H) (bf16x8){L[0], L[1], L[2], L[3], H[0], H[1], H[2], H[3]}
-  od = __builtin_amdgcn_mfma_f32_32x32x16_bf16(pa0, PK(l0, h0), od, 0, 0, 0);
-  od = __builtin_amdgcn_mfma_f32_32x32x16_bf16(pa1, PK(l1, h1), od, 0, 0, 0);
-  od = __builtin_amdgcn_mfma_f32_32x32x16_bf16(pa2, PK(l2, h2), od, 0, 0, 0);
-  od = __builtin_amdgcn_mfma_f32_32x32x16_bf16(pa3, PK(l3, h3), od, 0, 0, 0);
-#undef PK
-}
-template <int NCB> __device__ __forceinline__ void pv_all(f32x16* o, int vb, bf16x8 pa0, bf16x8 pa1, bf16x8 pa2, bf16x8 pa3) {
-  pv_one<0, NCB>(o[0], vb, pa0, pa1, pa2, pa3); pv_one<1, NCB>(o[1], vb, pa0, pa1, pa2, pa3);
-  if constexpr (NCB == 4) { pv_one<2, NCB>(o[2], vb, pa0, pa1, pa2, pa3); pv_one<3, NCB>(o[3], vb, pa0, pa1, pa2, pa3); }
-}
+__device__ __forceinline__ float max3f(float a, float b, float c) { float r; asm("v_max3_f32 %0, %1, %2, %3" : "=v"(r) : "v"(a), "v"(b), "v"(c)); return r; }
+__device__ __forceinline__ float max2f(float a, float b) { float r; asm("v_max_f32_e32 %0, %1, %2" : "=v"(r) : "v"(a), "v"(b)); return r; }
 struct Consts { const float* rel_bias; const float* sink; const float* lq1; const float* lk1; const float* lq2; const float* lk2; const float* subw; };
 
 template <int MODE>
-__device__ __forceinline__ void attn_unit(const bf16* __restrict__ P, bf16* __restrict__ CC, const Consts& cs, long rowbase, int S, int q0, int kt0, int NT, int hd, char* lds) {
+__device__ __forceinline__ void attn_unit(const bf16* __restrict__ P, bf16* __restrict__ CC, const Consts& cs, long rowbase, int q0, int kt0, int NT, int hd, lds_ptr lds) {
   constexpr int DV = MODE == 0 ? 128 : 64, KW = MODE == 0 ? 128 : 64, NCB = DV / 32, NLD = MODE == 0 ? 2 : 1;
-  constexpr int SHM_V = KVBLK * DV * 2, SHM_K = KVBLK * KW * 2;
-  const int tid = threadIdx.x, lane = tid & 63, r32 = lane & 31, hi = lane >> 5;
+  const int tid = fresh_tid(), lane = tid & 63, r32 = lane & 31, hi = lane >> 5;
   const int wid = __builtin_amdgcn_readfirstlane(tid >> 6), msel = wid >> 2, rg = wid & 3;
-  char* V_lds = lds + L_V; char* K_lds = lds + L_K;
-  float* wsf = (float*)(lds + L_WS) + wid * 64; float* li_l = wsf; float* al_l = wsf + 32;
-  float* tabw = (float*)(lds + L_TAB);
+  const lds_ptr K_lds = lds + L_K; const lds_ptr V_lds = lds + L_V;
+  const lds_fptr wsf = (lds_fptr)(lds + L_WS) + wid * 64; const lds_fptr li_l = wsf; const lds_fptr al_l = wsf + 32;
+  const lds_fptr tabw = (lds_fptr)(lds + L_TAB);
   int qcol, kcol, vcol, gcol, ocol, kq, bcol;
   if constexpr (MODE == 0) { qcol = 1280 + hd * 128 + msel * 64; kcol = 1792 + hd * 128; vcol = 2304 + hd * 128; gcol = 2816 + hd * 128; ocol = 512 + hd * 128; kq = msel * 64; bcol = 8 + hd; }
   else { const int kvh = hd >> 1, qh = kvh * 4 + (hd & 1) * 2 + msel; qcol = qh * 64; kcol = 512 + kvh * 64; vcol = 640 + kvh * 64; gcol = 768 + qh * 64; ocol = qh * 64; kq = 0; bcol = qh; }
   if constexpr (MODE == 0) {
-    for (int i = tid; i < 1024; i += 512) tabw[i] = 8.f * cs.rel_bias[t5_bucket(i - 512) * 12 + 8 + hd];
+    for (int i = tid; i < 1024; i += 512) tabw[i] = LOG2E * cs.rel_bias[t5_bucket(i - 512) * 12 + 8 + hd];
   } else {
     const int qh0 = (hd >> 1) * 4 + (hd & 1) * 2;
     for (int i = tid; i < 2048; i += 512) { const int rel = (i & 1023) - 512; const int a = rel < 0 ? -rel : rel;
-      tabw[i] = a <= 128 ? 8.f * cs.rel_bias[t5_bucket(rel) * 12 + qh0 + (i >> 10)] : -1e30f; }
+      tabw[i] = a <= 128 ? LOG2E * cs.rel_bias[t5_bucket(rel) * 12 + qh0 + (i >> 10)] : -1e30f; }
   }
-  const float* tab = tabw + (MODE == 1 ? msel * 1024 : 0);
+  const __attribute__((address_space(3))) float* tab = tabw + (MODE == 1 ? msel * 1024 : 0);
   float cLo = 0.f, cHi = 0.f;
-  if constexpr (MODE == 0) { cLo = 8.f * cs.rel_bias[15 * 12 + bcol]; cHi = 8.f * cs.rel_bias[31 * 12 + bcol]; }
-  float m_reg = -1e30f, l_reg = 0.f;
-  if constexpr (MODE == 1) { m_reg = 8.f * cs.sink[bcol]; l_reg = 1.f; }
+  if constexpr (MODE == 0) { cLo = __uint_as_float(__builtin_amdgcn_readfirstlane(__float_as_uint(LOG2E * cs.rel_bias[15 * 12 + bcol])));
+                             cHi = __uint_as_float(__builtin_amdgcn_readfirstlane(__float_as_uint(LOG2E * cs.rel_bias[31 * 12 + bcol]))); }
+  float mhat = 0.f, l_reg = 0.f;
+  if constexpr (MODE == 1) { mhat = LOG2E * cs.sink[bcol]; l_reg = 1.f; }
   f32x16 o[NCB];
 #pragma unroll
   for (int d = 0; d < NCB; ++d) o[d] = f32x16{};
@@ -339,45 +289,67 @@
   const int kbase = kt0 * KVBLK;
   const bf16* Kg = P + (size_t)(rowbase + kbase + sr) * LDP + kcol + sc;
   const bf16* Vg = P + (size_t)(rowbase + kbase + sr) * LDP + vcol + sc;
-  const int vst0 = v_st<NCB>(sr, sc), vst1 = v_st<NCB>(32 + sr, sc), kst0 = kswz<KW>(sr, sc * 2), kst1 = kswz<KW>(32 + sr, sc * 2);
-  const int vb0 = (int)(uintptr_t)V_lds + v_rd_base(lane);
-  struct { bf16x8 vs0, vs1, ks0, ks1; } sr_[2];
-#define SLOAD(i, t) do { const size_t o_ = (size_t)(t) * KVBLK * LDP; sr_[i].vs0 = *reinterpret_cast<const bf16x8*>(Vg + o_); sr_[i].ks0 = *reinterpret_cast<const bf16x8*>(Kg + o_); \
-    if constexpr (NLD == 2) { sr_[i].vs1 = *reinterpret_cast<const bf16x8*>(Vg + o_ + 32 * LDP); sr_[i].ks1 = *reinterpret_cast<const bf16x8*>(Kg + o_ + 32 * LDP); } } while (0)
-#define SWRITE(b, i) do { *(bf16x8*)(V_lds + (b) * SHM_V + vst0) = sr_[i].vs0; *(bf16x8*)(K_lds + (b) * SHM_K + kst0) = sr_[i].ks0; \
-    if constexpr (NLD == 2) { *(bf16x8*)(V_lds + (b) * SHM_V + vst1) = sr_[i].vs1; *(bf16x8*)(K_lds + (b) * SHM_K + kst1) = sr_[i].ks1; } } while (0)
-#define SWAIT() do { if constexpr (NLD == 2) asm volatile("s_waitcnt vmcnt(4)" ::: "memory"); else asm volatile("s_waitcnt vmcnt(2)" ::: "memory"); } while (0)
+  typedef __attribute__((address_space(3))) bf16x8* lds_b8; typedef const __attribute__((address_space(3))) bf16x8* lds_cb8;
+  const lds_ptr kst0 = K_lds + kswz<KW>(sr, sc * 2), kst1 = K_lds + kswz<KW>(32 + sr, sc * 2), vst0 = V_lds + v_st<NCB>(sr, sc), vst1 = V_lds + v_st<NCB>(32 + sr, sc);
+  const lds_cptr vp0 = (lds_cptr)V_lds + v_rd_base(lane);
+  bf16x8 ks0, ks1, vs0, vs1;
+#define KLOAD(t) do { const size_t o_ = (size_t)(t) * KVBLK * LDP; ks0 = *reinterpret_cast<const bf16x8*>(Kg + o_); if constexpr (NLD == 2) ks1 = *reinterpret_cast<const bf16x8*>(Kg + o_ + 32 * LDP); } while (0)
+#define VLOAD(t) do { const size_t o_ = (size_t)(t) * KVBLK * LDP; vs0 = *reinterpret_cast<const bf16x8*>(Vg + o_); if constexpr (NLD == 2) vs1 = *reinterpret_cast<const bf16x8*>(Vg + o_ + 32 * LDP); } while (0)
+#define KWRITE(sl) do { *(lds_b8)(kst0 + (sl)) = ks0; if constexpr (NLD == 2) *(lds_b8)(kst1 + (sl)) = ks1; } while (0)
+#define VWRITE(sl) do { *(lds_b8)(vst0 + (sl)) = vs0; if constexpr (NLD == 2) *(lds_b8)(vst1 + (sl)) = vs1; } while (0)
+#define BAR() __syncthreads()
+  f32x16 negm; float cb_cur = 0.f; bool dirty = true;
+#define NEGM(t) do { float cbt_ = 0.f; if constexpr (MODE == 0) { const int k0_ = kbase + (t) * KVBLK; cbt_ = (k0_ > qw - 154 && k0_ < qw + 122) ? 0.f : (k0_ < qw ? cLo : cHi); } \
+    if (dirty || cbt_ != cb_cur) { cb_cur = cbt_; dirty = false; _Pragma("unroll") for (int r = 0; r < 16; ++r) negm[r] = cbt_ - mhat; asm volatile("" : "+v"(negm)); } } while (0)
+#define QKT(P0, P1, sl) do { _Pragma("unroll") for (int d0 = 0; d0 < 4; ++d0) { const int cbb_ = (kq + d0 * 16 + hi * 8) * 2; \
+      const bf16x8 b0_ = *(lds_cb8)((lds_cptr)K_lds + (sl) + kswz<KW>(r32, cbb_)), b1_ = *(lds_cb8)((lds_cptr)K_lds + (sl) + kswz<KW>(32 + r32, cbb_)); \
+      if (d0 == 0) { P0 = __builtin_amdgcn_mfma_f32_32x32x16_bf16(b0_, qr[0], negm, 0, 0, 0); P1 = __builtin_amdgcn_mfma_f32_32x32x16_bf16(b1_, qr[0], negm, 0, 0, 0); } \
+      else { P0 = __builtin_amdgcn_mfma_f32_32x32x16_bf16(b0_, qr[d0], P0, 0, 0, 0); P1 = __builtin_amdgcn_mfma_f32_32x32x16_bf16(b1_, qr[d0], P1, 0, 0, 0); } } } while (0)
+#define PSM(P0, P1, t, AL) do { \
+    asm volatile("s_nop 15\n\ts_nop 7" : "+v"(P0), "+v"(P1));     \
+    { const int k0_ = kbase + (t) * KVBLK; if (MODE == 1 || (k0_ > qw - 154 && k0_ < qw + 122)) { const int base_ = k0_ - qw - r32 + 4 * hi + 512; \
+        _Pragma("unroll") for (int r = 0; r < 16; ++r) { const int o_ = (r & 3) + 8 * (r >> 2); P0[r] += tab[base_ + o_]; P1[r] += tab[base_ + o_ + 32]; } } } \
+    float a_ = max3f(P0[0], P0[1], P1[0]), b_ = max3f(P0[2], P0[3], P1[1]); a_ = max3f(a_, P1[2], P1[3]); \
+    _Pragma("unroll") for (int r = 4; r < 16; r += 4) { a_ = max3f(a_, P0[r], P0[r + 1]); b_ = max3f(b_, P0[r + 2], P0[r + 3]); a_ = max3f(a_, P1[r], P1[r + 1]); b_ = max3f(b_, P1[r + 2], P1[r + 3]); } \
+    float pm_ = max2f(a_, b_); { auto rr = __builtin_amdgcn_permlane32_swap(__float_as_uint(pm_), __float_as_uint(pm_), false, false); pm_ = max2f(__uint_as_float(rr[0]), __uint_as_float(rr[1])); } \
+    AL = 1.f; \
+    if (__builtin_expect(__any(pm_ > THR2), 0)) { const float dl_ = fmaxf(pm_, 0.f); mhat += dl_; \
+      _Pragma("unroll") for (int r = 0; r < 16; ++r) { P0[r] -= dl_; P1[r] -= dl_; } \
+      AL = __builtin_amdgcn_exp2f(-dl_); dirty = true; } \
+    _Pragma("unroll") for (int r = 0; r < 16; ++r) P0[r] = __builtin_amdgcn_exp2f(P0[r]); } while (0)
+#define FSM(P0, P1, AL) do { \
+    _Pragma("unroll") for (int r = 0; r < 16; ++r) P1[r] = __builtin_amdgcn_exp2f(P1[r]); \
+    float ps0_ = P0[0] + P1[0], ps1_ = P0[1] + P1[1], ps2_ = P0[2] + P1[2], ps3_ = P0[3] + P1[3]; \
+    _Pragma("unroll") for (int r = 4; r < 16; r += 4) { ps0_ += P0[r] + P1[r]; ps1_ += P0[r + 1] + P1[r + 1]; ps2_ += P0[r + 2] + P1[r + 2]; ps3_ += P0[r + 3] + P1[r + 3]; } \
+    float ps_ = (ps0_ + ps1_) + (ps2_ + ps3_); \
+    { auto rr = __builtin_amdgcn_permlane32_swap(__float_as_uint(ps_), __float_as_uint(ps_), false, false); ps_ = __uint_as_float(rr[0]) + __uint_as_float(rr[1]); } \
+    l_reg = l_reg * AL + ps_; \
+    PK4(P0, 0, pa0); PK4(P0, 8, pa1); PK4(P1, 0, pa2); PK4(P1, 8, pa3); } while (0)
 #define RESC(a) do { if (__any((a) < 1.f)) { if (hi == 0) al_l[r32] = (a); asm volatile("s_waitcnt lgkmcnt(0)" ::: "memory"); \
     _Pragma("unroll") for (int d = 0; d < NCB; ++d) _Pragma("unroll") for (int r = 0; r < 16; ++r) o[d][r] *= al_l[crow(r, hi)]; } } while (0)
-#define BIAS(P0, P1, t, CB) do { const int k0_ = kbase + (t) * KVBLK; \
-    if (MODE == 1 || (k0_ > qw - 154 && k0_ < qw + 122)) { add_bias(P0, P1, tab, k0_ - qw - r32 + 4 * hi + 512); CB = 0.f; } \
-    else CB = (k0_ < qw) ? cLo : cHi; } while (0)
-  f32x16 pA0, pA1, pB0, pB1; float mnA, mnB, alA, alB, cbA, cbB; bf16x8 pa0, pa1, pa2, pa3;
-  constexpr int SE = 0, SO = 1;
-  SLOAD(SE, 0); asm volatile("s_waitcnt vmcnt(0)" ::: "memory"); SWRITE(0, SE); __syncthreads();
-  qkt<KW>(pA0, pA1, K_lds, qr, r32, hi, kq); BIAS(pA0, pA1, 0, cbA); partialSM(pA0, pA1, m_reg, mnA, alA, cbA);
-  SLOAD(SO, 1); if (2 < NT) SLOAD(SE, 2);
-  SWAIT(); SWRITE(1, SO); __syncthreads();
+#define PVB(D, sl) do { const lds_cptr vp_ = vp0 + (sl); \
+    const s16x4 l0 = vtr(vp_ + v_rd_off<NCB>(D, 0, 0)), h0 = vtr(vp_ + v_rd_off<NCB>(D, 0, 1)), l1 = vtr(vp_ + v_rd_off<NCB>(D, 1, 0)), h1 = vtr(vp_ + v_rd_off<NCB>(D, 1, 1)); \
+    const s16x4 l2 = vtr(vp_ + v_rd_off<NCB>(D, 2, 0)), h2 = vtr(vp_ + v_rd_off<NCB>(D, 2, 1)), l3 = vtr(vp_ + v_rd_off<NCB>(D, 3, 0)), h3 = vtr(vp_ + v_rd_off<NCB>(D, 3, 1)); \
+    o[D] = __builtin_amdgcn_mfma_f32_32x32x16_bf16(pa0, (bf16x8){l0[0], l0[1], l0[2], l0[3], h0[0], h0[1], h0[2], h0[3]}, o[D], 0, 0, 0); \
+    o[D] = __builtin_amdgcn_mfma_f32_32x32x16_bf16(pa1, (bf16x8){l1[0], l1[1], l1[2], l1[3], h1[0], h1[1], h1[2], h1[3]}, o[D], 0, 0, 0); \
+    o[D] = __builtin_amdgcn_mfma_f32_32x32x16_bf16(pa2, (bf16x8){l2[0], l2[1], l2[2], l2[3], h2[0], h2[1], h2[2], h2[3]}, o[D], 0, 0, 0); \
+    o[D] = __builtin_amdgcn_mfma_f32_32x32x16_bf16(pa3, (bf16x8){l3[0], l3[1], l3[2], l3[3], h3[0], h3[1], h3[2], h3[3]}, o[D], 0, 0, 0); } while (0)
+#define PV(sl) do { PVB(0, sl); __builtin_amdgcn_sched_barrier(0); PVB(1, sl); __builtin_amdgcn_sched_barrier(0); if constexpr (NCB == 4) { PVB(2, sl); __builtin_amdgcn_sched_barrier(0); PVB(3, sl); } } while (0)
+  f32x16 pA0, pA1, pB0, pB1; float alA, alB; bf16x8 pa0, pa1, pa2, pa3;
+  KLOAD(0); VLOAD(0); KWRITE(0); KLOAD(1);
+  BAR();
+  NEGM(0); QKT(pA0, pA1, 0); KWRITE(SLOTB); KLOAD(2);
+  PSM(pA0, pA1, 0, alA); VWRITE(0); VLOAD(1); BAR();
   for (int j = 1; j + 1 < NT; j += 2) {
-    SBAR(); qkt<KW>(pB0, pB1, K_lds + SHM_K, qr, r32, hi, kq);
-    finishSM(pA0, pA1, alA, l_reg, pa0, pa1, pa2, pa3); SBAR();
-    SLOAD(SO, j + 2); SBAR();
-    pv_all<NCB>(o, vb0, pa0, pa1, pa2, pa3); BIAS(pB0, pB1, j, cbB); partialSM(pB0, pB1, m_reg, mnB, alB, cbB);
-    __syncthreads(); SWAIT(); SWRITE(0, SE);
-    RESC(alB); __syncthreads();
-    SBAR(); qkt<KW>(pA0, pA1, K_lds, qr, r32, hi, kq);
-    finishSM(pB0, pB1, alB, l_reg, pa0, pa1, pa2, pa3); SBAR();
-    if (j + 3 < NT) SLOAD(SE, j + 3); SBAR();
-    pv_all<NCB>(o, vb0 + SHM_V, pa0, pa1, pa2, pa3); BIAS(pA0, pA1, j + 1, cbA); partialSM(pA0, pA1, m_reg, mnA, alA, cbA);
-    __syncthreads(); SWAIT(); SWRITE(1, SO);
-    RESC(alA); __syncthreads();
+    NEGM(j); QKT(pB0, pB1, SLOTB); FSM(pA0, pA1, alA); KWRITE(0); KLOAD(j + 2);
+    PV(0); PSM(pB0, pB1, j, alB); RESC(alB); VWRITE(SLOTB); VLOAD(j + 1); BAR();
+    NEGM(j + 1); QKT(pA0, pA1, 0); FSM(pB0, pB1, alB); KWRITE(SLOTB); if (j + 3 < NT) KLOAD(j + 3);
+    PV(SLOTB); PSM(pA0, pA1, j + 1, alA); RESC(alA); VWRITE(0); VLOAD(j + 2); BAR();
   }
-  SBAR(); qkt<KW>(pB0, pB1, K_lds + SHM_K, qr, r32, hi, kq);
-  finishSM(pA0, pA1, alA, l_reg, pa0, pa1, pa2, pa3); SBAR();
-  pv_all<NCB>(o, vb0, pa0, pa1, pa2, pa3); BIAS(pB0, pB1, NT - 1, cbB); partialSM(pB0, pB1, m_reg, mnB, alB, cbB);
-  __syncthreads(); RESC(alB);
-  finishSM(pB0, pB1, alB, l_reg, pa0, pa1, pa2, pa3); SBAR();
-  pv_all<NCB>(o, vb0 + SHM_V, pa0, pa1, pa2, pa3);
+  NEGM(NT - 1); QKT(pB0, pB1, SLOTB); FSM(pA0, pA1, alA);
+  PV(0); PSM(pB0, pB1, NT - 1, alB); RESC(alB); VWRITE(SLOTB); BAR();
+  FSM(pB0, pB1, alB);
+  PV(SLOTB);
   if (hi == 0) li_l[r32] = l_reg; asm volatile("s_waitcnt lgkmcnt(0)" ::: "memory");
   float rli[16];
 #pragma unroll
@@ -388,10 +360,10 @@
     for (int r = 0; r < 16; ++r) { const size_t row = trow + crow(r, hi);
 #pragma unroll
       for (int d0 = 0; d0 < NCB; ++d0) { const int col = d0 * 32 + r32; const float g = bf2f(P[row * LDP + gcol + col]); CC[row * DM + ocol + col] = f2bf(o[d0][r] * rli[r] * g); } }
-    __syncthreads();
+    BAR();
   } else {
-    float* X = (float*)lds;
-    __syncthreads();
+    const lds_fptr X = (lds_fptr)(lds + L_K);
+    BAR();
     if (msel == 1) {
 #pragma unroll
       for (int r = 0; r < 16; ++r)
@@ -402,7 +374,7 @@
 #pragma unroll
     for (int of = 1; of < 64; of <<= 1) { s1 += __shfl_xor(s1, of); s2 += __shfl_xor(s2, of); }
     const float lam = __expf(s1) - __expf(s2) + LAMBDA_INIT;
-    __syncthreads();
+    BAR();
     if (msel == 0) {
       float rn[16];
 #pragma unroll
@@ -419,15 +391,22 @@
 #pragma unroll
         for (int d0 = 0; d0 < NCB; ++d0) { const int col = d0 * 32 + r32; const float g = bf2f(P[row * LDP + gcol + col]); CC[row * DM + ocol + col] = f2bf(o[d0][r] * rn[r] * sw[d0] * g); } }
     }
-    __syncthreads();
+    BAR();
   }
-#undef SLOAD
-#undef SWRITE
-#undef SWAIT
+#undef KLOAD
+#undef VLOAD
+#undef KWRITE
+#undef VWRITE
+#undef BAR
+#undef NEGM
+#undef QKT
+#undef PSM
+#undef FSM
 #undef RESC
-#undef BIAS
-}
-#undef SBAR
+#undef PVB
+#undef PV
+}
+#undef PK4
 }
 
 constexpr int NWAVES = 8;
@@ -552,7 +531,8 @@
         *(GAS v4u*)(WT + (size_t)(row_off + n0 + n) * K + k0 + 8 * c) = o; }
     LDS_WAIT(); asm volatile("" ::: "memory");
 }
-__device__ __forceinline__ void p0_prologue(Frame& F) {
+__device__ __forceinline__ void p0_prologue(Frame& F0) {
+    Frame F = F0; F.tid = fresh_tid(); F.lane = F.tid & 63;
     LAS float* scr = (LAS float*)(F.lds + RING_OFF + F.wave * 16384);
     const int gw = F.vcu * NWAVES + F.wave, NGW = F.G * NWAVES;
     constexpr int I_IN = (DM / 64) * (DIN / 32), I_OUT = (DM / 64) * (DM / 32);
@@ -573,7 +553,7 @@
             float acc[12];
 #pragma unroll
             for (int b = 0; b < 12; ++b) acc[b] = 0.f;
-#pragma unroll 4
+#pragma unroll 32
             for (int i = 0; i < 256; ++i) { const int k = 4 * i + kg; const float w = F.w_ada[(size_t)k * 3072 + n0 + col];
                 const f32x4 s0 = *(const LAS f32x4*)(sc + k * 12), s1 = *(const LAS f32x4*)(sc + k * 12 + 4), s2 = *(const LAS f32x4*)(sc + k * 12 + 8);
                 acc[0] += s0[0] * w; acc[1] += s0[1] * w; acc[2] += s0[2] * w; acc[3] += s0[3] * w; acc[4] += s1[0] * w; acc[5] += s1[1] * w;
@@ -586,35 +566,59 @@
         }
     }
 }
-__device__ __forceinline__ void p1_modulate(Frame& F) {
+__device__ __forceinline__ void p1_modulate(Frame& F0) {
+    Frame F = F0; F.tid = fresh_tid(); F.lane = F.tid & 63;
+    constexpr int RPW = 4;
     const int gw = F.vcu * NWAVES + F.wave, NGW = F.G * NWAVES;
-    for (int m = gw; m < NTOK; m += NGW) {
-        const int b = tok_batch(m);
-        const float* xrow = m < NPROMPT ? F.xp + (size_t)m * DM : F.xs + (size_t)(m - NPROMPT) * DM;
+    for (int m0 = gw * RPW; m0 < NTOK; m0 += NGW * RPW) {
+        const int b = tok_batch(m0);
+        const float* xrow = m0 < NPROMPT ? F.xp + (size_t)m0 * DM : F.xs + (size_t)(m0 - NPROMPT) * DM;
         const GAS f32x4* xr = (const GAS f32x4*)xrow + F.lane;
         const GAS f32x4* sh = (const GAS f32x4*)(F.MOD + b * 3072) + F.lane; const GAS f32x4* scl = (const GAS f32x4*)(F.MOD + b * 3072 + 1024) + F.lane;
-        GAS unsigned long long* o8 = (GAS unsigned long long*)(F.U + (size_t)m * DM) + F.lane;
-#pragma unroll
-        for (int j = 0; j < 4; ++j) { const f32x4 v = xr[64 * j] * scl[64 * j] + sh[64 * j];
-            o8[64 * j] = (unsigned long long)pk2(v.x, v.y) | ((unsigned long long)pk2(v.z, v.w) << 32); }
-    }
-}
-__device__ __forceinline__ void p5_layernorm(Frame& F) {
+        GAS unsigned long long* o8 = (GAS unsigned long long*)(F.U + (size_t)m0 * DM) + F.lane;
+        f32x4 xv[RPW][4];
+#pragma unroll
+        for (int r = 0; r < RPW; ++r)
+#pragma unroll
+            for (int j = 0; j < 4; ++j) xv[r][j] = xr[r * 256 + 64 * j];
+#pragma unroll
+        for (int j = 0; j < 4; ++j) { const f32x4 s4 = scl[64 * j], t4 = sh[64 * j];
+#pragma unroll
+            for (int r = 0; r < RPW; ++r) { const f32x4 v = xv[r][j] * s4 + t4;
+                o8[r * 256 + 64 * j] = (unsigned long long)pk2(v.x, v.y) | ((unsigned long long)pk2(v.z, v.w) << 32); } }
+    }
+}
+__device__ __forceinline__ void p5_layernorm(Frame& F0) {
+    Frame F = F0; F.tid = fresh_tid(); F.lane = F.tid & 63;
+    constexpr int RPW = 4;
     const int gw = F.vcu * NWAVES + F.wave, NGW = F.G * NWAVES;
-    f32x4 gg[4], bb[4];
-#pragma unroll
-    for (int j = 0; j < 4; ++j) { gg[j] = ((const GAS f32x4*)F.ln_g)[F.lane + 64 * j]; bb[j] = ((const GAS f32x4*)F.ln_b)[F.lane + 64 * j]; }
-    for (int m = gw; m < NTOK; m += NGW) {
-        GAS f32x4* p = (GAS f32x4*)(F.out + (size_t)m * DM) + F.lane;
-        f32x4 v[4]; float s = 0.f;
-#pragma unroll
-        for (int j = 0; j < 4; ++j) { v[j] = p[64 * j]; s += (v[j].x + v[j].y) + (v[j].z + v[j].w); }
-        const float mean = wave_sum(s) * (1.f / DM); float s2 = 0.f;
-#pragma unroll
-        for (int j = 0; j < 4; ++j) { v[j] = v[j] - mean; s2 += (v[j].x * v[j].x + v[j].y * v[j].y) + (v[j].z * v[j].z + v[j].w * v[j].w); }
-        const float rstd = 1.f / sqrtf(wave_sum(s2) * (1.f / DM) + LN_EPS);
-#pragma unroll
-        for (int j = 0; j < 4; ++j) p[64 * j] = v[j] * rstd * gg[j] + bb[j];
+    for (int m0 = gw * RPW; m0 < NTOK; m0 += NGW * RPW) {
+        GAS f32x4* p = (GAS f32x4*)(F.out + (size_t)m0 * DM) + F.lane;
+        f32x4 v[RPW][4]; float s[RPW], s2[RPW];
+#pragma unroll
+        for (int r = 0; r < RPW; ++r)
+#pragma unroll
+            for (int j = 0; j < 4; ++j) v[r][j] = p[r * 256 + 64 * j];
+#pragma unroll
+        for (int r = 0; r < RPW; ++r) { s[r] = 0.f;
+#pragma unroll
+            for (int j = 0; j < 4; ++j) s[r] += (v[r][j].x + v[r][j].y) + (v[r][j].z + v[r][j].w); }
+#pragma unroll
+        for (int o = 1; o < 64; o <<= 1)
+#pragma unroll
+            for (int r = 0; r < RPW; ++r) s[r] += __shfl_xor(s[r], o);
+#pragma unroll
+        for (int r = 0; r < RPW; ++r) { const float mean = s[r] * (1.f / DM); s2[r] = 0.f;
+#pragma unroll
+            for (int j = 0; j < 4; ++j) { v[r][j] = v[r][j] - mean; s2[r] += (v[r][j].x * v[r][j].x + v[r][j].y * v[r][j].y) + (v[r][j].z * v[r][j].z + v[r][j].w * v[r][j].w); } }
+#pragma unroll
+        for (int o = 1; o < 64; o <<= 1)
+#pragma unroll
+            for (int r = 0; r < RPW; ++r) s2[r] += __shfl_xor(s2[r], o);
+#pragma unroll
+        for (int j = 0; j < 4; ++j) { const f32x4 gg = ((const GAS f32x4*)F.ln_g)[F.lane + 64 * j], bb = ((const GAS f32x4*)F.ln_b)[F.lane + 64 * j];
+#pragma unroll
+            for (int r = 0; r < RPW; ++r) { const float rstd = 1.f / sqrtf(s2[r] * (1.f / DM) + LN_EPS); p[r * 256 + 64 * j] = v[r][j] * rstd * gg + bb; } }
     }
 }
 
@@ -644,21 +648,21 @@
     if (IN(1)) { p1_modulate(F); if (BOTH(1)) GRID_BAR(1); }
     if (IN(2)) {
         pg8::Gemm g{F.U, F.Win_t, NTOK, DIN, DM}; pg8::StaticOrder S; S.init(NTOK, DIN, F.G, (int)blockIdx.x);
-        pg8::EpiProj E{F.PROJ, DIN};
+        pg8::EpiProj E{F.PROJ, DIN, att::QSCALE};
         pg8::gemm_phase<pg8::EpiProj, pg8::StaticOrder, PG8_ALIGN, PG8_SP2>(F.lds + RING_OFF, g, S, E);
         if (BOTH(2)) GRID_BAR(2);
     }
     if (IN(3)) {
         const att::Consts cs{args.in[16], args.in[10], args.in[11], args.in[12], args.in[13], args.in[14], args.in[15]};
         const att::bf16* P = (const att::bf16*)F.PROJ; att::bf16* CC = (att::bf16*)F.U;
-        char* al = (char*)lds + RING_OFF;
+        att::lds_ptr al = (att::lds_ptr)(F.lds + RING_OFF);
         for (int s = F.vcu; s < 512; s += F.G) {
             const int v = s & 255, bh = v >> 5, qt = (v & 31) + 32 * (s >> 8);
-            att::attn_unit<0>(P, CC, cs, (long)NPROMPT + (long)(bh >> 2) * SEQ_S, SEQ_S, qt * 128, 0, SEQ_S / 64, bh & 3, al);
+            att::attn_unit<0>(P, CC, cs, (long)NPROMPT + (long)(bh >> 2) * SEQ_S, qt * 128, 0, SEQ_S / 64, bh & 3, al);
         }
         for (int s = F.vcu; s < 1024; s += F.G) {
             const int v = s & 255, bh = (v >> 5) * 4 + (s >> 8), qt = v & 31;
-            att::attn_unit<0>(P, CC, cs, (long)(bh >> 2) * SEQ_P, SEQ_P, qt * 128, 0, SEQ_P / 64, bh & 3, al);
+            att::attn_unit<0>(P, CC, cs, (long)(bh >> 2) * SEQ_P, qt * 128, 0, SEQ_P / 64, bh & 3, al);
         }
         for (int s = F.vcu; s < 1536; s += F.G) {
             const int v = s & 255, uid = v * 6 + (s >> 8), blk = uid >> 2, hd = uid & 3;
@@ -666,7 +670,7 @@
             if (blk < 256) { rowbase = (long)(blk >> 5) * SEQ_P; S = SEQ_P; qb = blk & 31; }
             else { const int bb = blk - 256; rowbase = (long)NPROMPT + (long)(bb >> 6) * SEQ_S; S = SEQ_S; qb = bb & 63; }
             const int q0 = qb * 128, klo = q0 - 128 < 0 ? 0 : q0 - 128, khi = q0 + 256 > S ? S : q0 + 256;
-            att::attn_unit<1>(P, CC, cs, rowbase, S, q0, klo / 64, (khi - klo) / 64, hd, al);
+            att::attn_unit<1>(P, CC, cs, rowbase, q0, klo / 64, (khi - klo) / 64, hd, al);
         }
         if (BOTH(3)) GRID_BAR(3);
     }
```

Measured after the change: 1.726 ms. -2.7%, faster.
